# Optimization experiments

Measured on AMD Instinct MI355X. Metric: run time of the kernel, lower is better.

## Reference

```python
"""Two consecutive layers of a conditioned hybrid decoder trunk, one inference step for a prompt group and a sample group sharing all weights.

Layer l (both groups):
  h  = RMSNorm_pre(x) * (1 + scale1(c)) + shift1(c)
  one combined input projection of h -> [q | k | v | pool-in | B | C | h_conv | 3 branch gates]
  branch A: multi-scale trailing-mean pooling minus token (windows 2/4/8/16 on 4 channel groups), per-group linear map, per-channel scale, projection to D_MODEL
  branch B: W_b( B * causal_dwconv3( C * h_conv ) )
  branch C: dilated sliding-window attention, head groups (128,1),(512,4),(2048,16), keys gathered by stride, T5 relative bias;
            the three groups' per-head outputs are combined weighted by their softmax denominators, projected to D_MODEL
  merged = sum_i sigmoid(gate_i) * branch_i ; mix = merged @ W_o
  x = x + gate1(c) * RMSNorm_post(mix)
  ConvFFN: u = (RMSNorm_pre2(x)*(1+scale2)+shift2) @ W_up ; u = causal_dwconv3(u) ; f = gelu(u_gate)*u_val @ W_down
  x = x + gate2(c) * RMSNorm_post2(f)

Inputs: x_prompt (BATCH, SEQ, D_MODEL), x_sample (DEC_BATCH, DEC_SEQ, D_MODEL), c_prompt (BATCH, D_MODEL), c_sample (DEC_BATCH, D_MODEL),
  cache_kv_w128  (DEPTH, DEC_BATCH, min(128, PAST_LEN), 2, 4, 64)   k/v of head group (128,1), last positions
  cache_kv_w512  (DEPTH, DEC_BATCH, min(512, PAST_LEN), 2, 4, 64)
  cache_kv_w2048 (DEPTH, DEC_BATCH, min(2048, PAST_LEN), 2, 4, 64)
  state_pool     (DEPTH, DEC_BATCH, 15, 512)      last 15 pooling-input rows
  state_conv     (DEPTH, DEC_BATCH, 2, 512)       last 2 rows of C*h_conv
  state_ffn_conv (DEPTH, DEC_BATCH, 2, 2*D_FF)    last 2 up-projected FFN rows
  followed by the weights.
Returns (y_prompt (BATCH, SEQ, D_MODEL), y_sample (DEC_BATCH, DEC_SEQ, D_MODEL),
  kv128_p (DEPTH, BATCH, min(128,SEQ), 2, 4, 64), kv512_p (DEPTH, BATCH, min(512,SEQ), 2, 4, 64), kv2048_p (DEPTH, BATCH, min(2048,SEQ), 2, 4, 64),
  pool_p (DEPTH, BATCH, 15, 512), conv_p (DEPTH, BATCH, 2, 512), ffn_p (DEPTH, BATCH, 2, 2*D_FF),
  kv128_s, kv512_s, kv2048_s (DEPTH, DEC_BATCH, DEC_SEQ, 2, 4, 64) new k/v rows to append to each window buffer,
  pool_s (DEPTH, DEC_BATCH, 15, 512), conv_s (DEPTH, DEC_BATCH, 2, 512), ffn_s (DEPTH, DEC_BATCH, 2, 2*D_FF) updated states)
"""
import math
import jax, jax.numpy as jnp
from jax import lax
import numpy as np

D_MODEL = 2048
BATCH = 2
SEQ = 4096
DEPTH = 2
DEC_BATCH = 8
DEC_SEQ = 1
PAST_LEN = 16384

HEAD_DIM = 64
HEADS_PER_GROUP = 4
ATTN_GROUPS = ((128, 1), (512, 4), (2048, 16))
N_ATTN_GROUPS = len(ATTN_GROUPS)
N_HEADS = N_ATTN_GROUPS * HEADS_PER_GROUP
ATTN_WIDTH = N_HEADS * HEAD_DIM
ATTN_OUT = HEADS_PER_GROUP * HEAD_DIM
N_DIL_KEYS = 128
N_BUCKETS = 32
MAX_DISTANCE = 2048
ATTN_SCALE = HEAD_DIM ** -0.5
POOL_WINDOWS = (2, 4, 8, 16)
POOL_GROUP = D_MODEL // 16
POOL_WIDTH = len(POOL_WINDOWS) * POOL_GROUP
POOL_STATE = max(POOL_WINDOWS) - 1
CONV_CH = D_MODEL // 4
CONV_K = 3
D_FF = 5632
FFN_CONV_K = 3
N_BRANCH = 3
N_IN = 3 * ATTN_WIDTH + POOL_WIDTH + 3 * CONV_CH + N_BRANCH * D_MODEL
SPLITS = (ATTN_WIDTH, 2 * ATTN_WIDTH, 3 * ATTN_WIDTH,
          3 * ATTN_WIDTH + POOL_WIDTH,
          3 * ATTN_WIDTH + POOL_WIDTH + CONV_CH,
          3 * ATTN_WIDTH + POOL_WIDTH + 2 * CONV_CH,
          3 * ATTN_WIDTH + POOL_WIDTH + 3 * CONV_CH)
N_MOD = 6
EPS = 1e-6
NEG_INF = -1e30


def rms_norm(x, g):
    xf = x.astype(jnp.float32)
    y = xf * lax.rsqrt(jnp.mean(xf * xf, axis=-1, keepdims=True) + EPS)
    return (y * g.astype(jnp.float32)).astype(x.dtype)


def causal_dwconv(u_ext, w):
    k = w.shape[0]
    n = u_ext.shape[1] - (k - 1)
    return sum(u_ext[:, i:i + n] * w[i] for i in range(k))


def group_rel_bias(rel_bias):
    n = np.arange(N_DIL_KEYS + 1)
    max_exact = N_BUCKETS // 2
    out = []
    for g, (_, d) in enumerate(ATTN_GROUPS):
        dist = n * d
        large = max_exact + (np.log(np.maximum(dist, 1) / max_exact) / math.log(MAX_DISTANCE / max_exact)
                             * (N_BUCKETS - max_exact)).astype(np.int32)
        bucket = np.where(dist < max_exact, dist, np.minimum(large, N_BUCKETS - 1))
        out.append(rel_bias[bucket, g * HEADS_PER_GROUP:(g + 1) * HEADS_PER_GROUP].T)
    return jnp.stack(out)


def dilated_band_attention(q, k, v, bias, dilation):
    b, s, h, dh = q.shape
    n = N_DIL_KEYS
    L = s // dilation
    nb = -(-L // n)
    lp = nb * n

    def split(t):
        t = t.reshape(b, L, dilation, h, dh).transpose(0, 2, 1, 3, 4)
        return jnp.pad(t, ((0, 0), (0, 0), (0, lp - L), (0, 0), (0, 0)))

    def kblocks(t):
        t = jnp.pad(split(t), ((0, 0), (0, 0), (n, 0), (0, 0), (0, 0))).reshape(b, dilation, nb + 1, n, h, dh)
        return jnp.concatenate([t[:, :, :-1], t[:, :, 1:]], axis=3)

    qs = split(q).reshape(b, dilation, nb, n, h, dh)
    kb, vb = kblocks(k), kblocks(v)
    a_idx = np.arange(n)[:, None]
    c_idx = np.arange(2 * n)[None, :]
    dist = a_idx + n - c_idx
    band = (dist >= 0) & (dist <= n)
    key_idx = np.arange(nb)[:, None] * n - n + np.arange(2 * n)[None, :]
    valid = band[None] & (key_idx >= 0)[:, None, :]
    bias_qk = bias[:, np.clip(dist, 0, n)].astype(jnp.float32)
    s_ = jnp.einsum('brnqhd,brnkhd->brnhqk', qs, kb, preferred_element_type=jnp.float32) * ATTN_SCALE
    s_ = jnp.where(valid[None, None, :, None], s_ + bias_qk, NEG_INF)
    m = jnp.max(s_, axis=-1, keepdims=True)
    p = jnp.exp(s_ - m)
    l = jnp.sum(p, axis=-1, keepdims=True)
    o = jnp.einsum('brnhqk,brnkhd->brnqhd', (p / l).astype(v.dtype), vb)
    lse = (m + jnp.log(l))[..., 0]
    o = o.reshape(b, dilation, lp, h, dh)[:, :, :L].transpose(0, 2, 1, 3, 4).reshape(b, s, h, dh)
    lse = lse.transpose(0, 1, 2, 4, 3).reshape(b, dilation, lp, h)[:, :, :L].transpose(0, 2, 1, 3).reshape(b, s, h)
    return o, lse


def dilated_cache_attention(q, k_ext, v_ext, bias, dilation, n_past):
    t = q.shape[1]
    idx = n_past + np.arange(t)[:, None] - dilation * np.arange(N_DIL_KEYS + 1)[None, :]
    valid = idx >= 0
    idx = np.maximum(idx, 0)
    kg, vg = k_ext[:, idx], v_ext[:, idx]
    s_ = jnp.einsum('bthd,btnhd->bhtn', q, kg, preferred_element_type=jnp.float32) * ATTN_SCALE
    s_ = jnp.where(valid[None, None], s_ + bias[:, None, :].astype(jnp.float32), NEG_INF)
    m = jnp.max(s_, axis=-1, keepdims=True)
    p = jnp.exp(s_ - m)
    l = jnp.sum(p, axis=-1, keepdims=True)
    o = jnp.einsum('bhtn,btnhd->bthd', (p / l).astype(v_ext.dtype), vg)
    lse = (m + jnp.log(l))[..., 0].transpose(0, 2, 1)
    return o, lse


def combine_groups(outs, lses):
    o = jnp.stack(outs, axis=2)
    wgt = jax.nn.softmax(jnp.stack(lses, axis=2), axis=2)
    return jnp.einsum('btgh,btghd->bthd', wgt.astype(o.dtype), o)


def pool_prompt(p):
    _, s, _ = p.shape
    cs = jnp.pad(jnp.cumsum(p.astype(jnp.float32), axis=1), ((0, 0), (1, 0), (0, 0)))
    t = np.arange(s)
    means = []
    for gi, w in enumerate(POOL_WINDOWS):
        lo = np.maximum(t + 1 - w, 0)
        cg = cs[..., gi * POOL_GROUP:(gi + 1) * POOL_GROUP]
        cnt = (t + 1 - lo).astype(np.float32)
        means.append((cg[:, t + 1] - cg[:, lo]) / cnt[None, :, None])
    return jnp.concatenate(means, axis=-1) - p.astype(jnp.float32)


def pool_step(state, p):
    ext = jnp.concatenate([state, p], axis=1)
    cs = jnp.pad(jnp.cumsum(ext.astype(jnp.float32), axis=1), ((0, 0), (1, 0), (0, 0)))
    m = POOL_STATE + np.arange(p.shape[1])
    means = []
    for gi, w in enumerate(POOL_WINDOWS):
        cg = cs[..., gi * POOL_GROUP:(gi + 1) * POOL_GROUP]
        means.append((cg[:, m + 1] - cg[:, m + 1 - w]) / w)
    return jnp.concatenate(means, axis=-1) - p.astype(jnp.float32), ext[:, -POOL_STATE:]


def run_layer(x, c, lw, bias_g, hist):
    (norm_g, w_ada, b_ada, w_in, w_attn_br, w_pool_grp, pool_scale, w_pool_br,
     conv_w, w_conv_br, w_o, w_up, ffn_conv_w, w_down) = lw
    nb, t, _ = x.shape
    mod = (jax.nn.silu(c) @ w_ada + b_ada).reshape(nb, N_MOD, 1, D_MODEL)
    h = rms_norm(x, norm_g[0]) * (1 + mod[:, 1]) + mod[:, 0]
    q, k, v, p, gb, gc, hc, gl = jnp.split(h @ w_in, SPLITS, axis=-1)
    hs = (nb, t, N_ATTN_GROUPS, HEADS_PER_GROUP, HEAD_DIM)
    q, k, v = q.reshape(hs), k.reshape(hs), v.reshape(hs)
    u = gc * hc
    outs, lses = [], []
    if hist is None:
        for g, (_, d) in enumerate(ATTN_GROUPS):
            o, lse = dilated_band_attention(q[:, :, g], k[:, :, g], v[:, :, g], bias_g[g], d)
            outs.append(o)
            lses.append(lse)
        new_kv = [jnp.stack([k[:, -min(w, t):, g], v[:, -min(w, t):, g]], axis=2)
                  for g, (w, _) in enumerate(ATTN_GROUPS)]
        pm = pool_prompt(p)
        new_pool = p[:, -POOL_STATE:]
        u_ext = jnp.pad(u, ((0, 0), (CONV_K - 1, 0), (0, 0)))
    else:
        kv_caches, pool_state, conv_state, ffn_state = hist
        for g, (_, d) in enumerate(ATTN_GROUPS):
            cache = kv_caches[g]
            k_ext = jnp.concatenate([cache[:, :, 0], k[:, :, g]], axis=1)
            v_ext = jnp.concatenate([cache[:, :, 1], v[:, :, g]], axis=1)
            o, lse = dilated_cache_attention(q[:, :, g], k_ext, v_ext, bias_g[g], d, cache.shape[1])
            outs.append(o)
            lses.append(lse)
        new_kv = [jnp.stack([k[:, :, g], v[:, :, g]], axis=2) for g in range(N_ATTN_GROUPS)]
        pm, new_pool = pool_step(pool_state, p)
        u_ext = jnp.concatenate([conv_state, u], axis=1)
    br_c = combine_groups(outs, lses).reshape(nb, t, ATTN_OUT) @ w_attn_br
    pg = pm.astype(x.dtype).reshape(nb, t, len(POOL_WINDOWS), POOL_GROUP)
    pz = jnp.einsum('btgc,gce->btge', pg, w_pool_grp).reshape(nb, t, POOL_WIDTH)
    br_a = (pz * pool_scale) @ w_pool_br
    br_b = (gb * causal_dwconv(u_ext, conv_w)) @ w_conv_br
    new_conv = u_ext[:, -(CONV_K - 1):]
    gates = jax.nn.sigmoid(gl.reshape(nb, t, N_BRANCH, D_MODEL))
    merged = gates[:, :, 0] * br_a + gates[:, :, 1] * br_b + gates[:, :, 2] * br_c
    x = x + mod[:, 2] * rms_norm(merged @ w_o, norm_g[1])
    h2 = rms_norm(x, norm_g[2]) * (1 + mod[:, 4]) + mod[:, 3]
    up = h2 @ w_up
    if hist is None:
        up_ext = jnp.pad(up, ((0, 0), (FFN_CONV_K - 1, 0), (0, 0)))
    else:
        up_ext = jnp.concatenate([hist[3], up], axis=1)
    uc = causal_dwconv(up_ext, ffn_conv_w)
    f = (jax.nn.gelu(uc[..., :D_FF], approximate=True) * uc[..., D_FF:]) @ w_down
    new_ffn = up_ext[:, -(FFN_CONV_K - 1):]
    x = x + mod[:, 5] * rms_norm(f, norm_g[3])
    return x, (new_kv[0], new_kv[1], new_kv[2], new_pool, new_conv, new_ffn)


def setup_inputs(seed: int = 0) -> dict:
    key = jax.random.key(seed)
    ks = jax.random.split(key, 24)
    f32 = jnp.float32
    nrm = lambda k, shape, scale: jax.random.normal(k, shape, f32) * scale
    lc = [min(w, PAST_LEN) for w, _ in ATTN_GROUPS]
    return {
        'x_prompt': nrm(ks[0], (BATCH, SEQ, D_MODEL), 1.0),
        'x_sample': nrm(ks[1], (DEC_BATCH, DEC_SEQ, D_MODEL), 1.0),
        'c_prompt': nrm(ks[2], (BATCH, D_MODEL), 1.0),
        'c_sample': nrm(ks[3], (DEC_BATCH, D_MODEL), 1.0),
        'cache_kv_w128': nrm(ks[4], (DEPTH, DEC_BATCH, lc[0], 2, HEADS_PER_GROUP, HEAD_DIM), 1.0),
        'cache_kv_w512': nrm(ks[5], (DEPTH, DEC_BATCH, lc[1], 2, HEADS_PER_GROUP, HEAD_DIM), 1.0),
        'cache_kv_w2048': nrm(ks[6], (DEPTH, DEC_BATCH, lc[2], 2, HEADS_PER_GROUP, HEAD_DIM), 1.0),
        'state_pool': nrm(ks[7], (DEPTH, DEC_BATCH, POOL_STATE, POOL_WIDTH), 1.0),
        'state_conv': nrm(ks[8], (DEPTH, DEC_BATCH, CONV_K - 1, CONV_CH), 1.0),
        'state_ffn_conv': nrm(ks[9], (DEPTH, DEC_BATCH, FFN_CONV_K - 1, 2 * D_FF), 1.0),
        'rel_bias': nrm(ks[10], (N_BUCKETS, N_HEADS), 0.5),
        'norm_g': 1.0 + nrm(ks[11], (DEPTH, 4, D_MODEL), 0.02),
        'w_ada': nrm(ks[12], (DEPTH, D_MODEL, N_MOD * D_MODEL), 0.5 * D_MODEL ** -0.5),
        'b_ada': nrm(ks[13], (DEPTH, N_MOD * D_MODEL), 0.01),
        'w_in': nrm(ks[14], (DEPTH, D_MODEL, N_IN), D_MODEL ** -0.5),
        'w_attn_br': nrm(ks[15], (DEPTH, ATTN_OUT, D_MODEL), ATTN_OUT ** -0.5),
        'w_pool_grp': nrm(ks[16], (DEPTH, len(POOL_WINDOWS), POOL_GROUP, POOL_GROUP), POOL_GROUP ** -0.5),
        'pool_scale': 1.0 + nrm(ks[17], (DEPTH, POOL_WIDTH), 0.1),
        'w_pool_br': nrm(ks[18], (DEPTH, POOL_WIDTH, D_MODEL), POOL_WIDTH ** -0.5),
        'conv_w': nrm(ks[19], (DEPTH, CONV_K, CONV_CH), CONV_K ** -0.5),
        'w_conv_br': nrm(ks[20], (DEPTH, CONV_CH, D_MODEL), CONV_CH ** -0.5),
        'w_o': nrm(ks[21], (DEPTH, D_MODEL, D_MODEL), D_MODEL ** -0.5),
        'w_up': nrm(ks[22], (DEPTH, D_MODEL, 2 * D_FF), D_MODEL ** -0.5),
        'ffn_conv_w': nrm(jax.random.fold_in(ks[23], 1), (DEPTH, FFN_CONV_K, 2 * D_FF), FFN_CONV_K ** -0.5),
        'w_down': nrm(jax.random.fold_in(ks[23], 2), (DEPTH, D_FF, D_MODEL), D_FF ** -0.5),
    }


def reference(x_prompt, x_sample, c_prompt, c_sample, cache_kv_w128, cache_kv_w512, cache_kv_w2048,
              state_pool, state_conv, state_ffn_conv, rel_bias, norm_g, w_ada, b_ada, w_in, w_attn_br,
              w_pool_grp, pool_scale, w_pool_br, conv_w, w_conv_br, w_o, w_up, ffn_conv_w, w_down):
    bias_g = group_rel_bias(rel_bias)
    yp, ys = x_prompt, x_sample
    st_p, st_s = [], []
    for l in range(DEPTH):
        lw = (norm_g[l], w_ada[l], b_ada[l], w_in[l], w_attn_br[l], w_pool_grp[l], pool_scale[l],
              w_pool_br[l], conv_w[l], w_conv_br[l], w_o[l], w_up[l], ffn_conv_w[l], w_down[l])
        yp, sp = run_layer(yp, c_prompt, lw, bias_g, None)
        hist = ((cache_kv_w128[l], cache_kv_w512[l], cache_kv_w2048[l]), state_pool[l], state_conv[l], state_ffn_conv[l])
        ys, ss = run_layer(ys, c_sample, lw, bias_g, hist)
        st_p.append(sp)
        st_s.append(ss)
    kv128_p, kv512_p, kv2048_p, pool_p, conv_p, ffn_p = [jnp.stack([s[i] for s in st_p]) for i in range(6)]
    kv128_s, kv512_s, kv2048_s, pool_s, conv_s, ffn_s = [jnp.stack([s[i] for s in st_s]) for i in range(6)]
    return (yp, ys, kv128_p, kv512_p, kv2048_p, pool_p, conv_p, ffn_p,
            kv128_s, kv512_s, kv2048_s, pool_s, conv_s, ffn_s)
```

## Files before the change

### kernel.hip

```cpp
#include <hip/hip_runtime.h>
#include <cstdint>
#include <cstdio>
#include <cmath>

#ifndef PROBE_RP
#define PROBE_RP 0
#define PROBE_RC 0
#endif
#ifndef MK_PER_PHASE
#define MK_PER_PHASE 0
#endif

#define LAS __attribute__((address_space(3)))
#define GAS __attribute__((address_space(1)))

namespace pg8 {
typedef unsigned short bf16_t;
typedef short bf16x8 __attribute__((ext_vector_type(8)));
typedef float f32x4 __attribute__((ext_vector_type(4)));
typedef unsigned u32x4 __attribute__((ext_vector_type(4)));
typedef unsigned u32x2 __attribute__((ext_vector_type(2)));
constexpr int BM = 256, BK = 64, HALF = 128, HTB = HALF * BK * 2, STAGE_BYTES = 8 * HTB, NXCD = 8, WGM = 8;

__host__ __device__ __forceinline__ int lds_byte(int r, int c) { const int st = (r >> 4) * 2 + (c >> 5), rr = r & 15, cc = c & 31, ob = rr * 64 + cc * 2; return st * 1024 + (ob ^ (((ob >> 9) & 1) << 5)); }
__host__ __device__ __forceinline__ void stage_rc(int b, int& R, int& C) { const int st = b / 1024, sb = b % 1024, swz = sb ^ (((sb >> 9) & 1) << 5); R = (st >> 1) * 16 + swz / 64; C = (st & 1) * 32 + (swz % 64) / 2; }
__host__ __device__ __forceinline__ int perm32(int rho) { const int n = rho >> 4, i = rho & 15; return 8 * (i >> 2) + 4 * n + (i & 3); }

struct Unit { int pm, pn, seg, nt; const char* a; const char* b; };
struct Gemm { const bf16_t* A; const bf16_t* Bt; int M, N, K, lda, ldb; };

__device__ __forceinline__ void tile_of(int wgid, int nM, int nN, int& pm, int& pn) {
    const int nwg = nM * nN; { const int q = nwg / NXCD, r = nwg % NXCD, xcd = wgid % NXCD, off = wgid / NXCD; wgid = (xcd < r ? xcd * (q + 1) : r * (q + 1) + (xcd - r) * q) + off; }
    const int nig = WGM * nN, gid = wgid / nig, fm = gid * WGM, gsz = (nM - fm) < WGM ? (nM - fm) : WGM;
    pm = fm + ((wgid % nig) % gsz); pn = (wgid % nig) / gsz;
}
struct StaticOrder {
    int nM, nN, nwg, G, c, nt; const char* A; const char* B; size_t tA, tB;
    __device__ void init(const Gemm& g, int G_, int c_) { nM = g.M / BM; nN = g.N / BM; nwg = nM * nN; G = G_; c = c_; nt = g.K / BK; A = (const char*)g.A; B = (const char*)g.Bt; tA = (size_t)BM * g.lda * 2; tB = (size_t)BM * g.ldb * 2; }
    __device__ bool next(int i, Unit& u) const {
        const long L = (long)i * G + c; if (L >= nwg) return false;
        tile_of((int)L, nM, nN, u.pm, u.pn); u.seg = 0; u.nt = nt; u.a = A + (size_t)u.pm * tA; u.b = B + (size_t)u.pn * tB; return true;
    }
};
struct SegOrder {
    int pm, pn; const char* A; const char* B; size_t tA, tB;
    __device__ void init(const Gemm& g, int c_) { tile_of(c_, g.M / BM, g.N / BM, pm, pn); A = (const char*)g.A; B = (const char*)g.Bt; tA = (size_t)BM * g.lda * 2; tB = (size_t)BM * g.ldb * 2; }
    __device__ bool next(int i, Unit& u) const {
        if (i >= 3) return false;
        u.pm = pm; u.pn = pn; u.seg = i; u.nt = (i == 2) ? 4 : 8; u.a = A + (size_t)pm * tA + (size_t)i * 1024; u.b = B + (size_t)pn * tB + (size_t)i * 1024; return true;
    }
};

__device__ __forceinline__ unsigned cvt_pk_bf16(float lo, float hi) { unsigned r; asm volatile("v_cvt_pk_bf16_f32 %0, %1, %2" : "=v"(r) : "v"(lo), "v"(hi)); return r; }
__device__ __forceinline__ float bf_lo(unsigned w) { return __uint_as_float(w << 16); }
__device__ __forceinline__ float bf_hi(unsigned w) { return __uint_as_float(w & 0xffff0000u); }

constexpr int EPI_LDS_OFF = 131072 + 2048;
struct EpiBf16 {
    static constexpr bool PERM = true, KEEP_ACC = false;
    bf16_t* O; int ldc; LAS unsigned char* lds;
    __device__ __forceinline__ void operator()(const f32x4 (&acc)[2][2][4][2], const Unit& u, int wr, int wc, int fr, int fq) const {
        LAS unsigned char* sc = lds + EPI_LDS_OFF + (wr * 4 + wc) * 1280;
        const int lane = fq * 16 + fr, lr = lane >> 2, ls = lane & 3;
        LAS u32x4* wp = (LAS u32x4*)(sc + fr * 80 + fq * 16);
        const LAS u32x4* rp = (const LAS u32x4*)(sc + lr * 80 + ls * 16);
        const int row0 = u.pm * BM + wr * 64 + lr, col0 = u.pn * BM + wc * 32 + 8 * ls;
#pragma unroll
        for (int ai = 0; ai < 2; ++ai)
#pragma unroll
            for (int m = 0; m < 4; ++m) { bf16_t* rowp = O + (size_t)(row0 + ai * HALF + m * 16) * ldc + col0;
#pragma unroll
                for (int bj = 0; bj < 2; ++bj) { const f32x4 v0 = acc[ai][bj][m][0], v1 = acc[ai][bj][m][1];
                    u32x4 w; w.x = cvt_pk_bf16(v0[0], v0[1]); w.y = cvt_pk_bf16(v0[2], v0[3]); w.z = cvt_pk_bf16(v1[0], v1[1]); w.w = cvt_pk_bf16(v1[2], v1[3]);
                    *wp = w; const u32x4 t = *rp;
                    *(u32x4*)(rowp + bj * HALF) = t; } }
    }
};
struct EpiF32 {
    static constexpr bool PERM = false, KEEP_ACC = false;
    float* C; int ldc;
    __device__ __forceinline__ void operator()(const f32x4 (&acc)[2][2][4][2], const Unit& u, int wr, int wc, int fr, int fq) const {
        const int row0 = u.pm * BM + wr * 64 + fr, col0 = u.pn * BM + wc * 32 + 4 * fq;
#pragma unroll
        for (int ai = 0; ai < 2; ++ai)
#pragma unroll
            for (int m = 0; m < 4; ++m) { float* rowp = C + (size_t)(row0 + ai * HALF + m * 16) * ldc + col0;
#pragma unroll
                for (int bj = 0; bj < 2; ++bj)
#pragma unroll
                    for (int n = 0; n < 2; ++n) *(f32x4*)(rowp + bj * HALF + n * 16) = acc[ai][bj][m][n]; }
    }
};
struct EpiGate {
    static constexpr bool PERM = true, KEEP_ACC = true;
    const bf16_t* gl0; int ldg; bf16_t* MG;
    __device__ __forceinline__ void operator()(f32x4 (&acc)[2][2][4][2], const Unit& u, int wr, int wc, int fr, int fq) const {
        const int row0 = u.pm * BM + wr * 64 + fr, col0 = u.pn * BM + wc * 32 + 8 * fq, seg = u.seg;
        const bf16_t* gn = gl0 + 2048 * seg;
        const bf16_t* gd = gl0 + 2048 * (seg < 2 ? seg + 1 : seg);
#pragma unroll
        for (int ai = 0; ai < 2; ++ai) {
            u32x4 gw[4][2], hw[4][2];
#pragma unroll
            for (int m = 0; m < 4; ++m)
#pragma unroll
                for (int bj = 0; bj < 2; ++bj) { const size_t o = (size_t)(row0 + ai * HALF + m * 16) * ldg + col0 + bj * HALF;
                    gw[m][bj] = *(const u32x4*)(gn + o); hw[m][bj] = *(const u32x4*)(gd + o); }
#pragma unroll
            for (int m = 0; m < 4; ++m)
#pragma unroll
                for (int bj = 0; bj < 2; ++bj) { const int r = row0 + ai * HALF + m * 16, c = col0 + bj * HALF;
                    const u32x4 g4 = gw[m][bj], h4 = hw[m][bj];
                    float g[8], h[8];
                    g[0] = bf_lo(g4.x); g[1] = bf_hi(g4.x); g[2] = bf_lo(g4.y); g[3] = bf_hi(g4.y); g[4] = bf_lo(g4.z); g[5] = bf_hi(g4.z); g[6] = bf_lo(g4.w); g[7] = bf_hi(g4.w);
                    h[0] = bf_lo(h4.x); h[1] = bf_hi(h4.x); h[2] = bf_lo(h4.y); h[3] = bf_hi(h4.y); h[4] = bf_lo(h4.z); h[5] = bf_hi(h4.z); h[6] = bf_lo(h4.w); h[7] = bf_hi(h4.w);
                    float v[8];
#pragma unroll
                    for (int j = 0; j < 8; ++j) { const float num = (seg < 2) ? (1.0f + __expf(-h[j])) : 1.0f;
                        v[j] = acc[ai][bj][m][j >> 2][j & 3] * num * __builtin_amdgcn_rcpf(1.0f + __expf(-g[j])); acc[ai][bj][m][j >> 2][j & 3] = v[j]; }
                    if (seg == 2) { u32x4 w; w.x = cvt_pk_bf16(v[0], v[1]); w.y = cvt_pk_bf16(v[2], v[3]); w.z = cvt_pk_bf16(v[4], v[5]); w.w = cvt_pk_bf16(v[6], v[7]);
                        *(u32x4*)(MG + (size_t)r * 2048 + c) = w; } }
        }
    }
};

template <class Epi, bool ALIGN_EPI, class Sched>
__device__ __forceinline__ void gemm_phase(LAS unsigned char* lds, const int tid, const Gemm g, const Sched& S, const Epi& E) {
    const int wid = __builtin_amdgcn_readfirstlane(tid >> 6), lane = tid & 63, wr = wid >> 2, wc = wid & 3, fr = lane & 15, fq = lane >> 4;
    unsigned voffA[2], voffB[2];
#pragma unroll
    for (int i = 0; i < 2; ++i) { int R, C; stage_rc(tid * 16 + i * 8192, R, C); const int Rb = Epi::PERM ? ((R & ~31) + perm32(R & 31)) : R;
        voffA[i] = (unsigned)(R * g.lda + C) * 2u; voffB[i] = (unsigned)(Rb * g.ldb + C) * 2u; }
    const size_t kstep = (size_t)(BK * 2);
    const size_t hstepA = (size_t)HALF * g.lda * 2, hstepB = (size_t)HALF * g.ldb * 2;
    const unsigned ldsw = (unsigned)wid * 1024u;
    const int aoff = lds_byte(wr * 64 + fr, fq * 8), boff = lds_byte(wc * 32 + fr, fq * 8);
#define PG8_SA(b, h) (((b) * 2 + (h)) * HTB)
#define PG8_SB(b, h) ((4 + (b) * 2 + (h)) * HTB)
#define PG8_STAGE(bufoff, gbase, voff) do { _Pragma("unroll") for (int _i = 0; _i < 2; ++_i) \
        __builtin_amdgcn_global_load_lds((const unsigned*)((const char*)(gbase) + (voff)[_i]), (LAS unsigned*)(lds + (bufoff) + ldsw + _i * 8192), 16, 0, 0); } while (0)
#define PG8_LDA(dst, b, h) do { _Pragma("unroll") for (int m = 0; m < 4; ++m) _Pragma("unroll") for (int k = 0; k < 2; ++k) dst[m][k] = *(const LAS bf16x8*)(lds + PG8_SA(b, h) + aoff + m * 2048 + k * 1024); } while (0)
#define PG8_LDB(dst, b, h) do { _Pragma("unroll") for (int n = 0; n < 2; ++n) _Pragma("unroll") for (int k = 0; k < 2; ++k) dst[n][k] = *(const LAS bf16x8*)(lds + PG8_SB(b, h) + boff + n * 2048 + k * 1024); } while (0)
#define PG8_MMA(ai, bj, At, Bt) do { __builtin_amdgcn_s_setprio(1); _Pragma("unroll") for (int m = 0; m < 4; ++m) _Pragma("unroll") for (int n = 0; n < 2; ++n) _Pragma("unroll") for (int k = 0; k < 2; ++k) \
        acc[ai][bj][m][n] = __builtin_amdgcn_mfma_f32_16x16x32_bf16(Bt[n][k], At[m][k], acc[ai][bj][m][n], 0, 0, 0); __builtin_amdgcn_s_setprio(0); } while (0)
#define PG8_WAIT_V(n) asm volatile("s_waitcnt vmcnt(" #n ")" ::: "memory")
#define PG8_WAIT_L(n) asm volatile("s_waitcnt lgkmcnt(" #n ")" ::: "memory")
#define PG8_BAR __builtin_amdgcn_s_barrier()
#define PG8_SCHED __builtin_amdgcn_sched_barrier(0)
    Unit cur, nxt; int ui = 0;
    if (!S.next(0, cur)) return;
    f32x4 acc[2][2][4][2];
#pragma unroll
    for (int a = 0; a < 2; ++a)
#pragma unroll
        for (int b = 0; b < 2; ++b)
#pragma unroll
            for (int m = 0; m < 4; ++m)
#pragma unroll
                for (int n = 0; n < 2; ++n) acc[a][b][m][n] = (f32x4){0.f, 0.f, 0.f, 0.f};
    bf16x8 At[4][2], B0[2][2], B1[2][2];
    const char* cA = cur.a; const char* cB = cur.b;
    PG8_STAGE(PG8_SB(0, 0), cB, voffB); PG8_STAGE(PG8_SB(0, 1), cB + hstepB, voffB); PG8_STAGE(PG8_SA(0, 0), cA, voffA); PG8_STAGE(PG8_SA(0, 1), cA + hstepA, voffA);
    if (wr == 1) PG8_BAR;
    PG8_WAIT_V(2); PG8_BAR;
    PG8_STAGE(PG8_SB(1, 0), cB + kstep, voffB); PG8_STAGE(PG8_SA(1, 0), cA + kstep, voffA); PG8_STAGE(PG8_SB(1, 1), cB + hstepB + kstep, voffB);
    PG8_WAIT_V(6); PG8_BAR;
    for (;;) {
        const bool has_next = S.next(ui + 1, nxt);
        const char* nA = has_next ? nxt.a : cA; const char* nB = has_next ? nxt.b : cB;
        const int nt = cur.nt;
        for (int t = 0; t < nt; t += 2) {
            const bool last = (t == nt - 2);
            const char* a1 = cA + (size_t)(t + 1) * kstep;
            const char* a2 = last ? nA : cA + (size_t)(t + 2) * kstep; const char* b2 = last ? nB : cB + (size_t)(t + 2) * kstep;
            const char* a3 = a2 + kstep; const char* b3 = b2 + kstep;
            PG8_LDB(B0, 0, 0); PG8_LDB(B1, 0, 1); PG8_SCHED; PG8_LDA(At, 0, 0); PG8_STAGE(PG8_SA(1, 1), a1 + hstepA, voffA);
            PG8_WAIT_V(8); PG8_WAIT_L(0); PG8_BAR; PG8_MMA(0, 0, At, B0); PG8_MMA(0, 1, At, B1); PG8_BAR; PG8_SCHED;
            PG8_LDA(At, 0, 1); PG8_STAGE(PG8_SB(0, 0), b2, voffB); PG8_STAGE(PG8_SB(0, 1), b2 + hstepB, voffB); PG8_STAGE(PG8_SA(0, 0), a2, voffA);
            PG8_WAIT_V(8); PG8_WAIT_L(0); PG8_BAR; PG8_MMA(1, 0, At, B0); PG8_MMA(1, 1, At, B1); PG8_BAR; PG8_SCHED;
            PG8_LDB(B0, 1, 0); PG8_LDB(B1, 1, 1); PG8_SCHED; PG8_LDA(At, 1, 0); PG8_STAGE(PG8_SA(0, 1), a2 + hstepA, voffA);
            PG8_WAIT_V(8); PG8_WAIT_L(0); PG8_BAR; PG8_MMA(0, 0, At, B0); PG8_MMA(0, 1, At, B1); PG8_BAR; PG8_SCHED;
            PG8_LDA(At, 1, 1); PG8_STAGE(PG8_SB(1, 0), b3, voffB); PG8_STAGE(PG8_SB(1, 1), b3 + hstepB, voffB); PG8_STAGE(PG8_SA(1, 0), a3, voffA);
            PG8_WAIT_V(8); PG8_WAIT_L(0); PG8_BAR; PG8_MMA(1, 0, At, B0); PG8_MMA(1, 1, At, B1); PG8_BAR; PG8_SCHED;
        }
        if constexpr (ALIGN_EPI) { if (wr == 0) PG8_BAR; }
        E(acc, cur, wr, wc, fr, fq);
        if (!has_next) break;
        if constexpr (!Epi::KEEP_ACC) {
#pragma unroll
        for (int a = 0; a < 2; ++a)
#pragma unroll
            for (int b = 0; b < 2; ++b)
#pragma unroll
                for (int m = 0; m < 4; ++m)
#pragma unroll
                    for (int n = 0; n < 2; ++n) acc[a][b][m][n] = (f32x4){0.f, 0.f, 0.f, 0.f};
        }
        cur = nxt; cA = nA; cB = nB; ++ui;
        if constexpr (ALIGN_EPI) { if (wr == 1) PG8_BAR; }
    }
    PG8_WAIT_V(0);
    if constexpr (!ALIGN_EPI) { if (wr == 0) PG8_BAR; }
    PG8_BAR;
#undef PG8_SA
#undef PG8_SB
#undef PG8_STAGE
#undef PG8_LDA
#undef PG8_LDB
#undef PG8_MMA
#undef PG8_WAIT_V
#undef PG8_WAIT_L
#undef PG8_BAR
#undef PG8_SCHED
}
}

typedef unsigned short bf16;
typedef unsigned v4u __attribute__((ext_vector_type(4)));
typedef unsigned v2u __attribute__((ext_vector_type(2)));
typedef float f32x4 __attribute__((ext_vector_type(4)));

constexpr int D_MODEL = 2048, BATCH = 2, SEQ = 4096, DEPTH = 2, DEC_BATCH = 8;
constexpr int MP = BATCH * SEQ, MT = MP + DEC_BATCH, NB = BATCH + DEC_BATCH;
constexpr int N_IN = 10496, D_FF = 5632, N_UP = 2 * D_FF, N_MOD = 6, K_BR = 1280;
constexpr int OFF_Q = 0, OFF_K = 768, OFF_V = 1536, OFF_P = 2304, OFF_GB = 2816, OFF_GC = 3328, OFF_HC = 3840, OFF_GL = 4352;
constexpr float EPS = 1e-6f;
constexpr int NWAVES = 8, NTHREADS = 512;
constexpr int LDS_BYTES = 147456;

constexpr size_t al256(size_t x) { return (x + 255) & ~(size_t)255; }
constexpr size_t WS_CTL = 0, CTL_BYTES = 1u << 20;
constexpr size_t SZ_WTIN = (size_t)N_IN * D_MODEL * 2, SZ_WTBR = (size_t)D_MODEL * K_BR * 2, SZ_WTO = (size_t)D_MODEL * D_MODEL * 2, SZ_WTUP = (size_t)N_UP * D_MODEL * 2, SZ_WTDN = (size_t)D_MODEL * D_FF * 2;
constexpr size_t WS_WTIN = WS_CTL + CTL_BYTES;
constexpr size_t WS_WTBR = WS_WTIN + DEPTH * SZ_WTIN;
constexpr size_t WS_WTO = WS_WTBR + DEPTH * SZ_WTBR;
constexpr size_t WS_WTUP = WS_WTO + DEPTH * SZ_WTO;
constexpr size_t WS_WTDN = WS_WTUP + DEPTH * SZ_WTUP;
constexpr size_t WS_MOD = WS_WTDN + DEPTH * SZ_WTDN;
constexpr size_t WS_BIAS = WS_MOD + al256((size_t)DEPTH * NB * N_MOD * D_MODEL * 4);
constexpr size_t WS_H = WS_BIAS + 8192;
constexpr size_t WS_Y = WS_H + al256((size_t)MT * D_MODEL * 2);
constexpr size_t WS_A2 = WS_Y + al256((size_t)MT * N_UP * 2);
constexpr size_t WS_T = WS_A2 + al256((size_t)MT * K_BR * 2);
constexpr size_t WS_MG = WS_T + al256((size_t)MT * D_MODEL * 4);
constexpr size_t WS_ACT = WS_MG + al256((size_t)MT * D_MODEL * 2);
constexpr size_t WS_XS = WS_ACT + al256((size_t)MT * D_FF * 2);
constexpr size_t WS_OG = WS_XS + al256((size_t)DEC_BATCH * D_MODEL * 4);
constexpr size_t WS_LSE = WS_OG + al256((size_t)MT * 768 * 2);
constexpr size_t WS_XB = WS_LSE + al256((size_t)MT * 12 * 4);
constexpr size_t WS_PM = WS_XB + al256((size_t)MP * D_MODEL * 2);
constexpr size_t WS_END = WS_PM + al256((size_t)8 * DEPTH * NB * N_MOD * D_MODEL * 4);

struct BucketTab { unsigned char b[3][132]; unsigned pad; };
struct Params {
    const float *x_prompt, *x_sample, *c_prompt, *c_sample, *c128, *c512, *c2048, *state_pool, *state_conv, *state_ffn, *rel_bias, *norm_g, *w_ada, *b_ada, *w_in,
        *w_attn_br, *w_pool_grp, *pool_scale, *w_pool_br, *conv_w, *w_conv_br, *w_o, *w_up, *ffn_conv_w, *w_down;
    float* out; unsigned char* ws;
    BucketTab tab;
    int ph_lo, ph_hi, rp, rc;
};

constexpr int PARAM_LDS_OFF = 131072 + 1024;
struct PL {
    LAS const unsigned char* b;
    __device__ __forceinline__ const float* ldp(int off) const { const LAS unsigned* q = (const LAS unsigned*)(b + off);
        const unsigned lo = __builtin_amdgcn_readfirstlane(q[0]), hi = __builtin_amdgcn_readfirstlane(q[1]); return (const float*)(const GAS float*)(((unsigned long long)hi << 32) | lo); }
#define PL_F(name) __device__ __forceinline__ const float* name() const { return ldp((int)offsetof(Params, name)); }
    PL_F(x_prompt)
    PL_F(x_sample)
    PL_F(c_prompt)
    PL_F(c_sample)
    PL_F(c128)
    PL_F(c512)
    PL_F(c2048)
    PL_F(state_pool)
    PL_F(state_conv)
    PL_F(state_ffn)
    PL_F(rel_bias)
    PL_F(norm_g)
    PL_F(w_ada)
    PL_F(b_ada)
    PL_F(w_in)
    PL_F(w_attn_br)
    PL_F(w_pool_grp)
    PL_F(pool_scale)
    PL_F(w_pool_br)
    PL_F(conv_w)
    PL_F(w_conv_br)
    PL_F(w_o)
    PL_F(w_up)
    PL_F(ffn_conv_w)
    PL_F(w_down)
#undef PL_F
    __device__ __forceinline__ int bucket(int g, int n) const { return (int)b[(int)offsetof(Params, tab) + g * 132 + n]; }
};
constexpr size_t O_YP = 0, O_YS = O_YP + (size_t)MP * D_MODEL;
constexpr size_t O_KVP0 = O_YS + (size_t)DEC_BATCH * D_MODEL;
constexpr size_t O_KVP1 = O_KVP0 + (size_t)DEPTH * BATCH * 128 * 512;
constexpr size_t O_KVP2 = O_KVP1 + (size_t)DEPTH * BATCH * 512 * 512;
constexpr size_t O_POOLP = O_KVP2 + (size_t)DEPTH * BATCH * 2048 * 512;
constexpr size_t O_CONVP = O_POOLP + (size_t)DEPTH * BATCH * 15 * 512;
constexpr size_t O_FFNP = O_CONVP + (size_t)DEPTH * BATCH * 2 * 512;
constexpr size_t O_KVS0 = O_FFNP + (size_t)DEPTH * BATCH * 2 * N_UP;
constexpr size_t O_KVS1 = O_KVS0 + (size_t)DEPTH * DEC_BATCH * 512;
constexpr size_t O_KVS2 = O_KVS1 + (size_t)DEPTH * DEC_BATCH * 512;
constexpr size_t O_POOLS = O_KVS2 + (size_t)DEPTH * DEC_BATCH * 512;
constexpr size_t O_CONVS = O_POOLS + (size_t)DEPTH * DEC_BATCH * 15 * 512;
constexpr size_t O_FFNS = O_CONVS + (size_t)DEPTH * DEC_BATCH * 2 * 512;
constexpr size_t O_END = O_FFNS + (size_t)DEPTH * DEC_BATCH * 2 * N_UP;

__device__ __forceinline__ float bf2f(bf16 v) { return __uint_as_float((unsigned)v << 16); }
__device__ __forceinline__ unsigned f2bf(float f) { unsigned u = __float_as_uint(f); return (u + 0x7fffu + ((u >> 16) & 1u)) >> 16; }
__device__ __forceinline__ unsigned pk2(float lo, float hi) { return pg8::cvt_pk_bf16(lo, hi); }
__device__ __forceinline__ float blo(unsigned w) { return __uint_as_float(w << 16); }
__device__ __forceinline__ float bhi(unsigned w) { return __uint_as_float(w & 0xffff0000u); }
__device__ __forceinline__ void unpack8(const v4u w, float (&f)[8]) { f[0] = blo(w.x); f[1] = bhi(w.x); f[2] = blo(w.y); f[3] = bhi(w.y); f[4] = blo(w.z); f[5] = bhi(w.z); f[6] = blo(w.w); f[7] = bhi(w.w); }
__device__ __forceinline__ v4u pack8(const float (&f)[8]) { v4u w; w.x = pk2(f[0], f[1]); w.y = pk2(f[2], f[3]); w.z = pk2(f[4], f[5]); w.w = pk2(f[6], f[7]); return w; }
typedef __bf16 bf16x2_t __attribute__((ext_vector_type(2)));
__device__ __forceinline__ float dot2bf(unsigned a, unsigned b, float acc) { return __builtin_amdgcn_fdot2_f32_bf16(__builtin_bit_cast(bf16x2_t, a), __builtin_bit_cast(bf16x2_t, b), acc, false); }
__device__ __forceinline__ float dot8(const v4u a, const v4u b, float acc) { acc = dot2bf(a.x, b.x, acc); acc = dot2bf(a.y, b.y, acc); acc = dot2bf(a.z, b.z, acc); return dot2bf(a.w, b.w, acc); }
__device__ __forceinline__ float wave_sum(float v) {
#pragma unroll
    for (int o = 1; o < 64; o <<= 1) v += __shfl_xor(v, o);
    return v; }
__device__ __forceinline__ float wave_max(float v) {
#pragma unroll
    for (int o = 1; o < 64; o <<= 1) v = fmaxf(v, __shfl_xor(v, o));
    return v; }
#define LDS_FENCE() asm volatile("s_waitcnt lgkmcnt(0)" ::: "memory")
__device__ __forceinline__ float reduce8(const float (&a)[8], int lane) {
    float b[4], c2[2], d;
    const bool h32 = (lane & 32) != 0, h16 = (lane & 16) != 0, h8 = (lane & 8) != 0;
#pragma unroll
    for (int i = 0; i < 4; ++i) { const float snd = h32 ? a[i] : a[i + 4], kep = h32 ? a[i + 4] : a[i]; b[i] = kep + __shfl_xor(snd, 32); }
#pragma unroll
    for (int i = 0; i < 2; ++i) { const float snd = h16 ? b[i] : b[i + 2], kep = h16 ? b[i + 2] : b[i]; c2[i] = kep + __shfl_xor(snd, 16); }
    { const float snd = h8 ? c2[0] : c2[1], kep = h8 ? c2[1] : c2[0]; d = kep + __shfl_xor(snd, 8); }
    d += __shfl_xor(d, 4); d += __shfl_xor(d, 2); d += __shfl_xor(d, 1);
    return d;
}
__device__ __forceinline__ float sigmoidf_(float x) { float e = __expf(-x); asm volatile("" : "+v"(e)); return __builtin_amdgcn_rcpf(1.0f + e); }
__device__ __forceinline__ float gelu_tanh(float x) {
    const float z = x * fmaf(-0.1029432396f, x * x, -2.3022081981f);
    return x * __builtin_amdgcn_rcpf(1.0f + __builtin_amdgcn_exp2f(z)); }

__device__ __forceinline__ int up_perm(int n) { return n < D_FF ? 256 * (n >> 7) + (n & 127) : 256 * ((n - D_FF) >> 7) + 128 + ((n - D_FF) & 127); }
__device__ __forceinline__ int up_unperm(int r) { return ((r >> 7) & 1) * D_FF + 128 * (r >> 8) + (r & 127); }
template <int N> __device__ __forceinline__ float dpp_ror(float x) { return __int_as_float(__builtin_amdgcn_mov_dpp(__float_as_int(x), 0x120 + N, 0xf, 0xf, false)); }
struct EpiFfn {
    static constexpr bool PERM = true, KEEP_ACC = false;
    bf16* ACT; bf16* UP; const float* fw;
    __device__ __forceinline__ void operator()(const f32x4 (&acc)[2][2][4][2], const pg8::Unit& u, int wr, int wc, int fr, int fq) const {
        const int row0 = u.pm * 256 + wr * 64 + fr, j0 = u.pn * 128 + wc * 32 + 8 * fq;
        v2u keep[2][4];
        f32x4 wga[2][3], wva[2][3];
#pragma unroll
        for (int n = 0; n < 2; ++n)
#pragma unroll
            for (int t = 0; t < 3; ++t) { wga[n][t] = *(const f32x4*)(fw + (size_t)t * N_UP + j0 + 4 * n); wva[n][t] = *(const f32x4*)(fw + (size_t)t * N_UP + D_FF + j0 + 4 * n); }
#pragma unroll
        for (int n = 0; n < 2; ++n) {
            const int j = j0 + 4 * n;
            f32x4 wg[3], wv[3];
#pragma unroll
            for (int t = 0; t < 3; ++t) { wg[t] = wga[n][t]; wv[t] = wva[n][t]; }
#pragma unroll
            for (int ai = 0; ai < 2; ++ai) {
                f32x4 g1p = (f32x4){0.f, 0.f, 0.f, 0.f}, g2p = g1p, v1p = g1p, v2p = g1p;
#pragma unroll
                for (int m = 0; m < 4; ++m) {
                    const f32x4 g = acc[ai][0][m][n], v = acc[ai][1][m][n];
                    f32x4 g1, g2, v1, v2, o;
#pragma unroll
                    for (int e = 0; e < 4; ++e) { g1[e] = dpp_ror<1>(g[e]); g2[e] = dpp_ror<2>(g[e]); v1[e] = dpp_ror<1>(v[e]); v2[e] = dpp_ror<2>(v[e]); }
                    {
                        const f32x4 pg1 = fr >= 1 ? g1 : g1p, pg2 = fr >= 2 ? g2 : g2p, pv1 = fr >= 1 ? v1 : v1p, pv2 = fr >= 2 ? v2 : v2p;
                        const f32x4 cg = wg[2] * g + wg[1] * pg1 + wg[0] * pg2, cv = wv[2] * v + wv[1] * pv1 + wv[0] * pv2;
                        const f32x4 z = cg * (cg * cg * (-0.1029432396f) + (-2.3022081981f));
                        f32x4 d;
#pragma unroll
                        for (int e = 0; e < 4; ++e) d[e] = __builtin_amdgcn_exp2f(z[e]);
                        d = d + 1.0f;
#pragma unroll
                        for (int e = 0; e < 4; ++e) d[e] = __builtin_amdgcn_rcpf(d[e]);
                        o = cg * d * cv; }
                    const int r = row0 + 128 * ai + 16 * m;
                    v2u pk; pk.x = pg8::cvt_pk_bf16(o[0], o[1]); pk.y = pg8::cvt_pk_bf16(o[2], o[3]);
                    if (n == 0) keep[ai][m] = pk;
                    else if (!(m == 0 && fr < 2)) { v4u w; w.x = keep[ai][m].x; w.y = keep[ai][m].y; w.z = pk.x; w.w = pk.y; *(v4u*)(ACT + (size_t)r * D_FF + j0) = w; }
                    if ((m == 0 && fr < 2) || (m == 3 && fr >= 14)) {
                        v2u rg, rv; rg.x = pg8::cvt_pk_bf16(g[0], g[1]); rg.y = pg8::cvt_pk_bf16(g[2], g[3]); rv.x = pg8::cvt_pk_bf16(v[0], v[1]); rv.y = pg8::cvt_pk_bf16(v[2], v[3]);
                        *(v2u*)(UP + (size_t)r * N_UP + j) = rg; *(v2u*)(UP + (size_t)r * N_UP + D_FF + j) = rv; }
                    g1p = g1; g2p = g2; v1p = v1; v2p = v2;
                }
            }
        }
    }
};
struct StBf16Up { bf16* O; __device__ __forceinline__ void operator()(int n, int r, float v) const { O[(size_t)r * N_UP + up_unperm(n)] = (bf16)f2bf(v); } };

struct Ctx {
    LAS unsigned char* lds; int tid, lane, wave, gw, NGW, bid, G;
};
struct StBf16 { bf16* O; int ld; __device__ __forceinline__ void operator()(int n, int r, float v) const { O[(size_t)r * ld + n] = (bf16)f2bf(v); } };
struct StF32 { float* O; int ld; __device__ __forceinline__ void operator()(int n, int r, float v) const { O[(size_t)r * ld + n] = v; } };

struct TItem { const float* src; bf16* dst; int N, ldt; };
__device__ __forceinline__ TItem titem_desc(const PL p, unsigned char* ws, int it) {
    constexpr int I_IN = (D_MODEL / 64) * (N_IN / 32), I_O = (D_MODEL / 64) * (D_MODEL / 32), I_UP = (D_MODEL / 64) * (N_UP / 32), I_DN = (D_FF / 64) * (D_MODEL / 32),
                  I_CV = (512 / 64) * (D_MODEL / 32), I_AT = (256 / 64) * (D_MODEL / 32), I_L = I_IN + I_O + I_UP + I_DN + I_CV + I_AT;
    const int l = it / I_L; int r = it % I_L;
    const float* W; bf16* WT; int N, ldt, koff = 0, k0, n0;
    if (r < I_IN) { W = p.w_in() + (size_t)l * D_MODEL * N_IN; N = N_IN; WT = (bf16*)(ws + WS_WTIN + l * SZ_WTIN); ldt = D_MODEL; k0 = 64 * (r / (N_IN / 32)); n0 = 32 * (r % (N_IN / 32)); }
    else if ((r -= I_IN) < I_O) { W = p.w_o() + (size_t)l * D_MODEL * D_MODEL; N = D_MODEL; WT = (bf16*)(ws + WS_WTO + l * SZ_WTO); ldt = D_MODEL; k0 = 64 * (r / (D_MODEL / 32)); n0 = 32 * (r % (D_MODEL / 32)); }
    else if ((r -= I_O) < I_UP) { W = p.w_up() + (size_t)l * D_MODEL * N_UP; N = N_UP; WT = (bf16*)(ws + WS_WTUP + l * SZ_WTUP); ldt = D_MODEL; k0 = 64 * (r / (N_UP / 32)); n0 = 32 * (r % (N_UP / 32)); }
    else if ((r -= I_UP) < I_DN) { W = p.w_down() + (size_t)l * D_FF * D_MODEL; N = D_MODEL; WT = (bf16*)(ws + WS_WTDN + l * SZ_WTDN); ldt = D_FF; k0 = 64 * (r / (D_MODEL / 32)); n0 = 32 * (r % (D_MODEL / 32)); }
    else if ((r -= I_DN) < I_CV) { W = p.w_conv_br() + (size_t)l * 512 * D_MODEL; N = D_MODEL; WT = (bf16*)(ws + WS_WTBR + l * SZ_WTBR); ldt = K_BR; koff = 512; k0 = 64 * (r / (D_MODEL / 32)); n0 = 32 * (r % (D_MODEL / 32)); }
    else { r -= I_CV; W = p.w_attn_br() + (size_t)l * 256 * D_MODEL; N = D_MODEL; WT = (bf16*)(ws + WS_WTBR + l * SZ_WTBR); ldt = K_BR; koff = 1024; k0 = 64 * (r / (D_MODEL / 32)); n0 = 32 * (r % (D_MODEL / 32)); }
    const int nrow = (N == N_UP) ? up_perm(n0) : n0;
    TItem t; t.src = W + (size_t)k0 * N + n0; t.dst = WT + (size_t)nrow * ldt + koff + k0; t.N = N; t.ldt = ldt; return t;
}
constexpr int N_TITEMS = DEPTH * ((D_MODEL / 64) * (N_IN / 32) + (D_MODEL / 64) * (D_MODEL / 32) + (D_MODEL / 64) * (N_UP / 32) + (D_FF / 64) * (D_MODEL / 32) + (512 / 64) * (D_MODEL / 32) + (256 / 64) * (D_MODEL / 32));
__device__ __forceinline__ void titem_load(const TItem& t, int lane, f32x4 (&v)[8]) {
    const float* s = t.src + (size_t)(8 * (lane >> 3)) * t.N + 4 * (lane & 7);
#pragma unroll
    for (int j = 0; j < 8; ++j) v[j] = __builtin_nontemporal_load((const f32x4*)(s + (size_t)j * t.N));
}
__device__ __forceinline__ void titem_store(const TItem& t, int lane, const f32x4 (&v)[8]) {
    bf16* d = t.dst + (size_t)(4 * (lane & 7)) * t.ldt + 8 * (lane >> 3);
#pragma unroll
    for (int e = 0; e < 4; ++e) { v4u o; o.x = pk2(v[0][e], v[1][e]); o.y = pk2(v[2][e], v[3][e]); o.z = pk2(v[4][e], v[5][e]); o.w = pk2(v[6][e], v[7][e]);
        *(v4u*)(d + (size_t)e * t.ldt) = o; }
}

__device__ __forceinline__ void phase_A(const PL p, const Ctx& c, unsigned char* ws) {
    { LAS float* scs = (LAS float*)c.lds;
      LAS float* red = (LAS float*)(c.lds + 10240);
      float* PM = (float*)(ws + WS_PM);
      for (int item = c.bid; item < DEPTH * 48 * 8; item += c.G) {
        const int layer = item / 384, ksl = (item % 384) / 48, cg = item % 48, c4 = c.lane & 7, ks = c.lane >> 3, k0 = ksl * 256;
        __syncthreads();
        for (int i = c.tid; i < NB * 256; i += NTHREADS) { const int b = i >> 8, k = k0 + (i & 255);
            const float v = (b < BATCH) ? p.c_prompt()[b * D_MODEL + k] : p.c_sample()[(b - BATCH) * D_MODEL + k]; scs[i] = v / (1.0f + __expf(-v)); }
        __syncthreads();
        const float* W = p.w_ada() + (size_t)layer * D_MODEL * (N_MOD * D_MODEL) + (size_t)(k0 + ks) * (N_MOD * D_MODEL) + cg * 256 + c.wave * 32 + 4 * c4;
        f32x4 acc[NB];
#pragma unroll
        for (int b = 0; b < NB; ++b) acc[b] = (f32x4){0.f, 0.f, 0.f, 0.f};
        for (int i0 = 0; i0 < 32; i0 += 8) {
            f32x4 w[8];
#pragma unroll
            for (int i = 0; i < 8; ++i) w[i] = __builtin_nontemporal_load((const f32x4*)(W + (size_t)((i0 + i) * 8) * (N_MOD * D_MODEL)));
#pragma unroll
            for (int i = 0; i < 8; ++i) { const int kk = (i0 + i) * 8 + ks;
#pragma unroll
                for (int b = 0; b < NB; ++b) acc[b] = acc[b] + w[i] * scs[b * 256 + kk]; }
        }
#pragma unroll
        for (int b = 0; b < NB; ++b) *(LAS f32x4*)(red + ((c.wave * 8 + ks) * NB + b) * 32 + 4 * c4) = acc[b];
        __syncthreads();
        for (int i = c.tid; i < NB * 256; i += NTHREADS) { const int b = i >> 8, col = i & 255, w = col >> 5, cc = col & 31; float sm = 0.f;
#pragma unroll
            for (int k8 = 0; k8 < 8; ++k8) sm += red[((w * 8 + k8) * NB + b) * 32 + cc];
            PM[((size_t)(ksl * DEPTH + layer) * NB + b) * (N_MOD * D_MODEL) + cg * 256 + col] = sm; }
      }
      __syncthreads(); }
    for (int it = c.gw; it < N_TITEMS; it += c.NGW) {
        const TItem t0 = titem_desc(p, ws, it);
        f32x4 v0[8];
        titem_load(t0, c.lane, v0);
        titem_store(t0, c.lane, v0);
    }
    for (int it = c.gw; it < DEPTH * 2048; it += c.NGW) {
        const int l = it / 2048, kc = (it % 2048) / 32, nb = it % 32, k0 = kc * 8, g = k0 >> 7, c0 = k0 & 127, n = nb * 64 + c.lane;
        const float* wpg = p.w_pool_grp() + (size_t)l * 4 * 128 * 128 + (size_t)(g * 128 + c0) * 128;
        const float* ps = p.pool_scale() + (size_t)l * 512 + g * 128;
        const float* wpb = p.w_pool_br() + (size_t)l * 512 * D_MODEL + (size_t)(g * 128) * D_MODEL + n;
        float acc[8];
#pragma unroll
        for (int j = 0; j < 8; ++j) acc[j] = 0.f;
        for (int e0 = 0; e0 < 128; e0 += 16) {
            float wb[16];
#pragma unroll
            for (int u = 0; u < 16; ++u) wb[u] = wpb[(size_t)(e0 + u) * D_MODEL];
#pragma unroll
            for (int u = 0; u < 16; ++u) { const float w = wb[u] * ps[e0 + u];
#pragma unroll
                for (int j = 0; j < 8; ++j) acc[j] = fmaf(wpg[j * 128 + e0 + u], w, acc[j]); }
        }
        *(v4u*)((bf16*)(ws + WS_WTBR + l * SZ_WTBR) + (size_t)n * K_BR + k0) = pack8(acc);
    }
    if (c.bid == 0) { float* biasT = (float*)(ws + WS_BIAS);
        for (int i = c.tid; i < 3 * 4 * 129; i += NTHREADS) { const int g = i / (4 * 129), h = (i / 129) % 4, n = i % 129; biasT[i] = p.rel_bias()[p.bucket(g, n) * 12 + g * 4 + h]; } }
}

__device__ __forceinline__ void modsum_phase(const PL p, const Ctx& c, unsigned char* ws) {
    const float* PM = (const float*)(ws + WS_PM); float* mod = (float*)(ws + WS_MOD);
    constexpr int NTOT = DEPTH * NB * N_MOD * D_MODEL;
    for (int i = c.gw * 64 + c.lane; i < NTOT; i += c.NGW * 64) {
        float v[8];
#pragma unroll
        for (int s8 = 0; s8 < 8; ++s8) v[s8] = PM[(size_t)s8 * NTOT + i];
        const int layer = i / (NB * N_MOD * D_MODEL), col = i % (N_MOD * D_MODEL);
        mod[i] = ((v[0] + v[1]) + (v[2] + v[3])) + ((v[4] + v[5]) + (v[6] + v[7])) + p.b_ada()[(size_t)layer * (N_MOD * D_MODEL) + col]; }
}

__device__ __forceinline__ void rownorm_phase(const Ctx& c, const float* xin_p, const bf16* xin_pb, const float* xin_s, const bf16* y, const float* g_post, const float* mod_y, int i_gate,
                                              float* xout_p, bf16* xout_pb, float* xout_s, const float* g_pre, const float* mod_h, int i_shift, int i_scale, bf16* H) {
    for (int row = c.gw; row < MT; row += c.NGW) {
        int lane_ = c.lane; asm volatile("" : "+v"(lane_));
        const int cr = row < MP ? row / SEQ : BATCH + (row - MP);
        f32x4 x[8];
        if (row < MP && xin_pb) {
            const v2u* xb = (const v2u*)(xin_pb + (size_t)row * D_MODEL) + lane_;
#pragma unroll
            for (int j = 0; j < 8; ++j) { const v2u w = xb[64 * j]; x[j] = (f32x4){blo(w.x), bhi(w.x), blo(w.y), bhi(w.y)}; }
        } else {
            const f32x4* xr = (const f32x4*)(row < MP ? xin_p + (size_t)row * D_MODEL : xin_s + (size_t)(row - MP) * D_MODEL) + lane_;
#pragma unroll
            for (int j = 0; j < 8; ++j) x[j] = xr[64 * j];
        }
        if (y) {
            const v2u* yr = (const v2u*)(y + (size_t)row * D_MODEL) + lane_;
            const f32x4* gp = (const f32x4*)g_post + lane_;
            const f32x4* gt = (const f32x4*)(mod_y + (size_t)cr * (N_MOD * D_MODEL) + (size_t)i_gate * D_MODEL) + lane_;
            f32x4 v[8], gpv[8], gtv[8]; float ss = 0.f;
#pragma unroll
            for (int j = 0; j < 8; ++j) { const v2u yw = yr[64 * j]; v[j] = (f32x4){blo(yw.x), bhi(yw.x), blo(yw.y), bhi(yw.y)}; gpv[j] = gp[64 * j]; gtv[j] = gt[64 * j]; }
#pragma unroll
            for (int j = 0; j < 8; ++j) ss += (v[j].x * v[j].x + v[j].y * v[j].y) + (v[j].z * v[j].z + v[j].w * v[j].w);
            const float rstd = 1.0f / sqrtf(wave_sum(ss) * (1.0f / D_MODEL) + EPS);
#pragma unroll
            for (int j = 0; j < 8; ++j) x[j] = x[j] + gtv[j] * (v[j] * rstd * gpv[j]);
        }
        asm volatile("" ::: "memory");
        f32x4 g2[8], shv[8], slv[8];
        if (g_pre) {
            const f32x4* gp = (const f32x4*)g_pre + lane_;
            const f32x4* sh = (const f32x4*)(mod_h + (size_t)cr * (N_MOD * D_MODEL) + (size_t)i_shift * D_MODEL) + lane_;
            const f32x4* sl = (const f32x4*)(mod_h + (size_t)cr * (N_MOD * D_MODEL) + (size_t)i_scale * D_MODEL) + lane_;
#pragma unroll
            for (int j = 0; j < 8; ++j) { g2[j] = gp[64 * j]; shv[j] = sh[64 * j]; slv[j] = sl[64 * j]; }
        }
        if (y) {
            if (row < MP && xout_pb) { v2u* xo = (v2u*)(xout_pb + (size_t)row * D_MODEL) + lane_;
#pragma unroll
                for (int j = 0; j < 8; ++j) { v2u w; w.x = pk2(x[j].x, x[j].y); w.y = pk2(x[j].z, x[j].w); xo[64 * j] = w;
                    x[j] = (f32x4){blo(w.x), bhi(w.x), blo(w.y), bhi(w.y)}; }
            } else { f32x4* xo = (f32x4*)(row < MP ? xout_p + (size_t)row * D_MODEL : xout_s + (size_t)(row - MP) * D_MODEL) + lane_;
#pragma unroll
                for (int j = 0; j < 8; ++j) xo[64 * j] = x[j]; } }
        if (g_pre) {
            float ss = 0.f;
#pragma unroll
            for (int j = 0; j < 8; ++j) ss += (x[j].x * x[j].x + x[j].y * x[j].y) + (x[j].z * x[j].z + x[j].w * x[j].w);
            const float rstd = 1.0f / sqrtf(wave_sum(ss) * (1.0f / D_MODEL) + EPS);
            v2u* ho = (v2u*)(H + (size_t)row * D_MODEL) + lane_;
#pragma unroll
            for (int j = 0; j < 8; ++j) { const f32x4 hv = x[j] * rstd * g2[j] * (slv[j] + 1.0f) + shv[j]; v2u w; w.x = pk2(hv.x, hv.y); w.y = pk2(hv.z, hv.w); ho[64 * j] = w; }
        }
    }
}

template <class F>
__device__ __forceinline__ void gemv8(const Ctx& c, int fw, int nfw, const bf16* A8, int lda, int K, const bf16* Bt, int ldb, int N, const F f) {
    const int kc = K / 8;
    for (int n = fw; n < N; n += nfw) {
        float acc[8];
#pragma unroll
        for (int r = 0; r < 8; ++r) acc[r] = 0.f;
        const bf16* br = Bt + (size_t)n * ldb;
        for (int ch = c.lane; ch < kc; ch += 64) { const v4u b = *(const v4u*)(br + ch * 8);
            v4u a[8];
#pragma unroll
            for (int r = 0; r < 8; ++r) a[r] = *(const v4u*)(A8 + (size_t)r * lda + ch * 8);
#pragma unroll
            for (int r = 0; r < 8; ++r) acc[r] = dot8(a[r], b, acc[r]); }
        const float v = reduce8(acc, c.lane);
        if ((c.lane & 7) == 0) f(n, ((c.lane >> 5) & 1) * 4 + ((c.lane >> 4) & 1) * 2 + ((c.lane >> 3) & 1), v);
    }
}
__device__ __forceinline__ void gemv8_branch(const Ctx& c, const bf16* A8  , const bf16* Bt  , const bf16* Y1s  , bf16* MGs) {
    constexpr int kc = K_BR / 8;
    for (int n = c.gw; n < D_MODEL; n += c.NGW) {
        float acc[3][8];
#pragma unroll
        for (int s = 0; s < 3; ++s)
#pragma unroll
            for (int r = 0; r < 8; ++r) acc[s][r] = 0.f;
        const bf16* br = Bt + (size_t)n * K_BR;
#pragma unroll
        for (int s = 0; s < 3; ++s) { const int ch = c.lane + 64 * s;
            if (ch < kc) { const v4u b = *(const v4u*)(br + ch * 8);
                v4u a[8];
#pragma unroll
                for (int r = 0; r < 8; ++r) a[r] = *(const v4u*)(A8 + (size_t)r * K_BR + ch * 8);
#pragma unroll
                for (int r = 0; r < 8; ++r) acc[s][r] = dot8(a[r], b, acc[s][r]); } }
        const float v0 = reduce8(acc[0], c.lane), v1 = reduce8(acc[1], c.lane), v2 = reduce8(acc[2], c.lane);
        const int rr = ((c.lane >> 5) & 1) * 4 + ((c.lane >> 4) & 1) * 2 + ((c.lane >> 3) & 1);
        if ((c.lane & 7) == 0) { const bf16* gl = Y1s + (size_t)rr * N_IN + OFF_GL + n;
            const float m = sigmoidf_(bf2f(gl[0])) * v0 + sigmoidf_(bf2f(gl[D_MODEL])) * v1 + sigmoidf_(bf2f(gl[2 * D_MODEL])) * v2;
            MGs[(size_t)rr * D_MODEL + n] = (bf16)f2bf(m); }
    }
}

typedef short bf16x8_t __attribute__((ext_vector_type(8)));
typedef short s16x4_t __attribute__((ext_vector_type(4)));
typedef float f32x4_t __attribute__((ext_vector_type(4)));
constexpr int AT_RS = 160;
constexpr int AT_K = 0, AT_V = 256 * AT_RS, AT_BIAS = 2 * 256 * AT_RS;
__device__ __forceinline__ s16x4_t vtr(const LAS unsigned char* p) { return __builtin_bit_cast(s16x4_t, __builtin_amdgcn_ds_read_tr16_b64_v4i16((LAS s16x4_t*)p)); }
struct AttnPre { v4u kv[4], vv[4]; float bias; bf16x8_t q0, q1; };
__device__ __forceinline__ void attn_prefetch(const bf16* Y, const float* biasT, int item, int tid, AttnPre& P) {
    const int lane = tid & 63, w = __builtin_amdgcn_readfirstlane(tid >> 6);
    const int b = item / 384, g = (item / 128) % 3, h = (item / 32) % 4, idx = item % 32;
    const int dil = (g == 0) ? 1 : (g == 1 ? 4 : 16), nbc = 32 / dil, r = idx / nbc, i0 = (idx % nbc) * 128;
    const int co = g * 256 + h * 64;
    const bf16* Yb = Y + (size_t)b * SEQ * N_IN;
#pragma unroll
    for (int ps = 0; ps < 4; ++ps) { const int rowl = ps * 64 + (tid >> 3), ch = tid & 7, ik = i0 - 128 + rowl;
        P.kv[ps] = (v4u){0u, 0u, 0u, 0u}; P.vv[ps] = (v4u){0u, 0u, 0u, 0u};
        if (ik >= 0) { const bf16* src = Yb + (size_t)(ik * dil + r) * N_IN + co + ch * 8; P.kv[ps] = *(const v4u*)(src + OFF_K); P.vv[ps] = *(const v4u*)(src + OFF_V); } }
    P.bias = (tid < 129) ? biasT[(g * 4 + h) * 129 + tid] : 0.f;
    const int a = lane & 15, quad = lane >> 4, tq = (i0 + 16 * w + a) * dil + r;
    const bf16* qp = Yb + (size_t)tq * N_IN + OFF_Q + co + 8 * quad; P.q0 = *(const bf16x8_t*)qp; P.q1 = *(const bf16x8_t*)(qp + 32);
}
__device__ __forceinline__ void attn_block_items(const bf16* Y, const float* biasT, bf16* OG, float* LSE, int first, int step, int nitems, LAS unsigned char* lds, int tid) {
  if (first >= nitems) return;
  AttnPre P;
  attn_prefetch(Y, biasT, first, tid, P);
  for (int item = first;;) {
    const int lane = tid & 63, w = __builtin_amdgcn_readfirstlane(tid >> 6);
    const int b = item / 384, g = (item / 128) % 3, h = (item / 32) % 4, idx = item % 32;
    const int dil = (g == 0) ? 1 : (g == 1 ? 4 : 16), nbc = 32 / dil, r = idx / nbc, i0 = (idx % nbc) * 128;
#pragma unroll
    for (int ps = 0; ps < 4; ++ps) { const int rowl = ps * 64 + (tid >> 3), ch = tid & 7;
        *(LAS v4u*)(lds + AT_K + rowl * AT_RS + ch * 16) = P.kv[ps]; *(LAS v4u*)(lds + AT_V + rowl * AT_RS + ch * 16) = P.vv[ps]; }
    if (tid < 129) ((LAS float*)(lds + AT_BIAS))[tid] = P.bias;
    bf16x8_t qf[2]; qf[0] = P.q0; qf[1] = P.q1;
    __syncthreads();
    const int nxt = item + step;
    if (nxt < nitems) attn_prefetch(Y, biasT, nxt, tid, P);
    const int a = lane & 15, quad = lane >> 4;
    const int tq = (i0 + 16 * w + a) * dil + r;
    f32x4_t sc[9];
#pragma unroll
    for (int j = 0; j < 9; ++j) { const LAS unsigned char* kp = lds + AT_K + (16 * w + 16 * j + a) * AT_RS + 16 * quad;
        const bf16x8_t k0 = *(const LAS bf16x8_t*)kp, k1 = *(const LAS bf16x8_t*)(kp + 64);
        f32x4_t acc = (f32x4_t){0.f, 0.f, 0.f, 0.f};
        acc = __builtin_amdgcn_mfma_f32_16x16x32_bf16(k0, qf[0], acc, 0, 0, 0);
        acc = __builtin_amdgcn_mfma_f32_16x16x32_bf16(k1, qf[1], acc, 0, 0, 0);
        sc[j] = acc; }
    const LAS float* sb = (const LAS float*)(lds + AT_BIAS);
    float m = -1e30f;
#pragma unroll
    for (int j = 0; j < 9; ++j)
#pragma unroll
        for (int e = 0; e < 4; ++e) { const int kk = 16 * j + 4 * quad + e, dist = a + 128 - kk, ik = i0 + 16 * w - 128 + kk;
            const bool valid = (dist >= 0) && (dist <= 128) && (ik >= 0);
            const int dc = dist < 0 ? 0 : (dist > 128 ? 128 : dist);
            const float s = valid ? sc[j][e] * 0.125f + sb[dc] : -1e30f;
            sc[j][e] = s; m = fmaxf(m, s); }
    m = fmaxf(m, __shfl_xor(m, 16)); m = fmaxf(m, __shfl_xor(m, 32));
    float l = 0.f;
#pragma unroll
    for (int j = 0; j < 9; ++j)
#pragma unroll
        for (int e = 0; e < 4; ++e) { const float pv = (sc[j][e] > -1e29f) ? __expf(sc[j][e] - m) : 0.f; sc[j][e] = pv; l += pv; }
    l += __shfl_xor(l, 16); l += __shfl_xor(l, 32);
    f32x4_t oacc[4];
#pragma unroll
    for (int dt = 0; dt < 4; ++dt) oacc[dt] = (f32x4_t){0.f, 0.f, 0.f, 0.f};
    const LAS unsigned char* vbase = lds + AT_V + (16 * w + 4 * quad + ((lane & 15) >> 2)) * AT_RS + 8 * (lane & 3);
#pragma unroll
    for (int ss = 0; ss < 5; ++ss) {
        v4u pw; pw.x = pk2(sc[2 * ss][0], sc[2 * ss][1]); pw.y = pk2(sc[2 * ss][2], sc[2 * ss][3]);
        if (ss < 4) { pw.z = pk2(sc[2 * ss + 1][0], sc[2 * ss + 1][1]); pw.w = pk2(sc[2 * ss + 1][2], sc[2 * ss + 1][3]); } else { pw.z = 0u; pw.w = 0u; }
        const bf16x8_t pb = __builtin_bit_cast(bf16x8_t, pw);
#pragma unroll
        for (int dt = 0; dt < 4; ++dt) {
            const s16x4_t lo = vtr(vbase + (32 * ss) * AT_RS + 32 * dt);
            s16x4_t hi = (s16x4_t){0, 0, 0, 0};
            if (ss < 4) hi = vtr(vbase + (32 * ss + 16) * AT_RS + 32 * dt);
            bf16x8_t va; va[0] = lo[0]; va[1] = lo[1]; va[2] = lo[2]; va[3] = lo[3]; va[4] = hi[0]; va[5] = hi[1]; va[6] = hi[2]; va[7] = hi[3];
            oacc[dt] = __builtin_amdgcn_mfma_f32_16x16x32_bf16(va, pb, oacc[dt], 0, 0, 0);
        }
    }
    const float il = 1.0f / l;
    bf16* op = OG + ((size_t)(b * SEQ + tq) * 3 + g) * 256 + h * 64 + 4 * quad;
#pragma unroll
    for (int dt = 0; dt < 4; ++dt) { v2u o; o.x = pk2(oacc[dt][0] * il, oacc[dt][1] * il); o.y = pk2(oacc[dt][2] * il, oacc[dt][3] * il); *(v2u*)(op + 16 * dt) = o; }
    if (quad == 0) LSE[((size_t)(b * SEQ + tq) * 3 + g) * 4 + h] = m + __logf(l);
    __syncthreads();
    if (nxt >= nitems) break;
    item = nxt;
  }
}
__device__ __forceinline__ void attn_combine_phase(const Ctx& c, const bf16* OG, const float* LSE, bf16* A2) {
    const int h = c.lane >> 4, d4 = (c.lane & 15) * 4;
    for (int tok = c.gw; tok < MT; tok += c.NGW) {
        const float l0 = LSE[(size_t)tok * 12 + h], l1 = LSE[(size_t)tok * 12 + 4 + h], l2 = LSE[(size_t)tok * 12 + 8 + h];
        const float mm = fmaxf(l0, fmaxf(l1, l2));
        const float w0 = __expf(l0 - mm), w1 = __expf(l1 - mm), w2 = __expf(l2 - mm), iw = 1.0f / (w0 + w1 + w2);
        const bf16* op = OG + (size_t)tok * 768 + h * 64 + d4;
        const v2u a0 = *(const v2u*)op, a1 = *(const v2u*)(op + 256), a2 = *(const v2u*)(op + 512);
        v2u o;
        o.x = pk2((w0 * blo(a0.x) + w1 * blo(a1.x) + w2 * blo(a2.x)) * iw, (w0 * bhi(a0.x) + w1 * bhi(a1.x) + w2 * bhi(a2.x)) * iw);
        o.y = pk2((w0 * blo(a0.y) + w1 * blo(a1.y) + w2 * blo(a2.y)) * iw, (w0 * bhi(a0.y) + w1 * bhi(a1.y) + w2 * bhi(a2.y)) * iw);
        *(v2u*)(A2 + (size_t)tok * K_BR + 1024 + h * 64 + d4) = o;
    }
}
__device__ __forceinline__ void attn_sample_item(const PL p, const bf16* Y, const float* biasT, bf16* OG, float* LSE, int layer, int bs, int h, int g, LAS float* ps, int lane) {
    const int row = MP + bs;
    const int dil = (g == 0) ? 1 : (g == 1 ? 4 : 16), Lc = 128 * dil;
    const float* cache = (g == 0 ? p.c128() : (g == 1 ? p.c512() : p.c2048())) + (size_t)(layer * DEC_BATCH + bs) * Lc * 512;
    const int co = g * 256 + h * 64;
    float q[64];
    { const v4u* qp = (const v4u*)(Y + (size_t)row * N_IN + OFF_Q + co);
#pragma unroll
      for (int i = 0; i < 8; ++i) { float f[8]; unpack8(qp[i], f);
#pragma unroll
          for (int e = 0; e < 8; ++e) q[8 * i + e] = f[e]; } }
    float s[3];
#pragma unroll
    for (int j = 0; j < 3; ++j) { const int n = lane + 64 * j; s[j] = -1e30f;
        if (n <= 128) { float d = 0.f;
            if (n == 0) { const v4u* kp = (const v4u*)(Y + (size_t)row * N_IN + OFF_K + co);
#pragma unroll
                for (int i = 0; i < 8; ++i) { float f[8]; unpack8(kp[i], f);
#pragma unroll
                    for (int e = 0; e < 8; ++e) d = fmaf(q[8 * i + e], f[e], d); } }
            else { const f32x4* kp = (const f32x4*)(cache + (size_t)(Lc - n * dil) * 512 + h * 64);
#pragma unroll
                for (int i = 0; i < 16; ++i) { const f32x4 kv = kp[i]; d = fmaf(q[4 * i], kv.x, d); d = fmaf(q[4 * i + 1], kv.y, d); d = fmaf(q[4 * i + 2], kv.z, d); d = fmaf(q[4 * i + 3], kv.w, d); } }
            s[j] = d * 0.125f + biasT[(g * 4 + h) * 129 + n]; } }
    const float m = wave_max(fmaxf(s[0], fmaxf(s[1], s[2])));
    float pj[3], l = 0.f;
#pragma unroll
    for (int j = 0; j < 3; ++j) { pj[j] = (s[j] > -1e29f) ? __expf(s[j] - m) : 0.f; l += pj[j]; }
    l = wave_sum(l);
    LDS_FENCE();
#pragma unroll
    for (int j = 0; j < 3; ++j) ps[lane + 64 * j] = pj[j];
    LDS_FENCE();
    const int d4 = 4 * (lane & 15), kq = lane >> 4;
    f32x4 o = (f32x4){0.f, 0.f, 0.f, 0.f};
    const float* vb = cache + (size_t)Lc * 512 + 256 + h * 64 + d4;
#pragma unroll 8
    for (int i = 0; i < 32; ++i) { const int n = 4 * i + kq + 1; const f32x4 vv = *(const f32x4*)(vb - (long)n * dil * 512); o = o + vv * ps[n]; }
    if (kq == 0) { const v2u w = *(const v2u*)(Y + (size_t)row * N_IN + OFF_V + co + d4); const float p0 = ps[0];
        o.x = fmaf(p0, blo(w.x), o.x); o.y = fmaf(p0, bhi(w.x), o.y); o.z = fmaf(p0, blo(w.y), o.z); o.w = fmaf(p0, bhi(w.y), o.w); }
#pragma unroll
    for (int e = 0; e < 4; ++e) { float t = o[e]; t += __shfl_xor(t, 16); t += __shfl_xor(t, 32); o[e] = t; }
    const float il = 1.0f / l;
    if (kq == 0) { v2u w; w.x = pk2(o.x * il, o.y * il); w.y = pk2(o.z * il, o.w * il); *(v2u*)(OG + ((size_t)row * 3 + g) * 256 + h * 64 + d4) = w; }
    if (lane == 0) LSE[((size_t)row * 3 + g) * 4 + h] = m + __logf(l);
    LDS_FENCE();
}
__device__ __forceinline__ void poolconv_row(const PL p, const bf16* Y, bf16* A2, int layer, int row, int lane) {
    const bf16* yr = Y + (size_t)row * N_IN;
    const int c0 = lane * 8, w = 2 << (lane >> 4);
    float cur[8], s[8];
    unpack8(*(const v4u*)(yr + OFF_P + c0), cur);
#pragma unroll
    for (int j = 0; j < 8; ++j) s[j] = cur[j];
    float inv;
    if (row < MP) { const int t = row % SEQ, cnt = (t + 1 < w) ? (t + 1) : w;
        for (int i = 1; i < cnt; ++i) { float f[8]; unpack8(*(const v4u*)(yr - (size_t)i * N_IN + OFF_P + c0), f);
#pragma unroll
            for (int j = 0; j < 8; ++j) s[j] += f[j]; }
        inv = 1.0f / (float)cnt;
    } else { const float* st = p.state_pool() + (size_t)(layer * DEC_BATCH + (row - MP)) * 15 * 512 + c0;
        for (int i = 1; i < w; ++i) { const f32x4 a = *(const f32x4*)(st + (size_t)(15 - i) * 512), b = *(const f32x4*)(st + (size_t)(15 - i) * 512 + 4);
            s[0] += a.x; s[1] += a.y; s[2] += a.z; s[3] += a.w; s[4] += b.x; s[5] += b.y; s[6] += b.z; s[7] += b.w; }
        inv = 1.0f / (float)w; }
    float pm[8];
#pragma unroll
    for (int j = 0; j < 8; ++j) pm[j] = s[j] * inv - cur[j];
    float gb[8], gc[8], hc[8], u0[8], u1[8], u2[8];
    unpack8(*(const v4u*)(yr + OFF_GB + c0), gb); unpack8(*(const v4u*)(yr + OFF_GC + c0), gc); unpack8(*(const v4u*)(yr + OFF_HC + c0), hc);
#pragma unroll
    for (int j = 0; j < 8; ++j) { u0[j] = gc[j] * hc[j]; u1[j] = 0.f; u2[j] = 0.f; }
    if (row < MP) { const int t = row % SEQ;
        if (t >= 1) { unpack8(*(const v4u*)(yr - N_IN + OFF_GC + c0), gc); unpack8(*(const v4u*)(yr - N_IN + OFF_HC + c0), hc);
#pragma unroll
            for (int j = 0; j < 8; ++j) u1[j] = gc[j] * hc[j]; }
        if (t >= 2) { unpack8(*(const v4u*)(yr - 2 * N_IN + OFF_GC + c0), gc); unpack8(*(const v4u*)(yr - 2 * N_IN + OFF_HC + c0), hc);
#pragma unroll
            for (int j = 0; j < 8; ++j) u2[j] = gc[j] * hc[j]; }
    } else { const float* st = p.state_conv() + (size_t)(layer * DEC_BATCH + (row - MP)) * 2 * 512 + c0;
#pragma unroll
        for (int j = 0; j < 8; ++j) { u2[j] = st[j]; u1[j] = st[512 + j]; } }
    const float* cw = p.conv_w() + (size_t)layer * 3 * 512 + c0;
    float cb[8];
#pragma unroll
    for (int j = 0; j < 8; ++j) cb[j] = gb[j] * (u2[j] * cw[j] + u1[j] * cw[512 + j] + u0[j] * cw[1024 + j]);
    *(v4u*)(A2 + (size_t)row * K_BR + c0) = pack8(pm);
    *(v4u*)(A2 + (size_t)row * K_BR + 512 + c0) = pack8(cb);
}
__device__ __forceinline__ void mixer_phase(const PL p, const Ctx& c, int layer, unsigned char* ws, float* outp) {
    const bf16* Y = (const bf16*)(ws + WS_Y); bf16* A2 = (bf16*)(ws + WS_A2); const float* biasT = (const float*)(ws + WS_BIAS);
    LAS float* ps = (LAS float*)(c.lds + c.wave * 1024);
    float* out = outp;
    const int gtid = c.gw * 64 + c.lane, gsz = c.NGW * 64;
    { constexpr int NQ = BATCH * (128 + 512 + 2048) * 64;
      for (int q0 = gtid; q0 < NQ; q0 += 4 * gsz) {
          v4u v[4]; float* dst[4];
#pragma unroll
          for (int u = 0; u < 4; ++u) { const int q = q0 + u * gsz; dst[u] = nullptr;
              if (q < NQ) { const int pidx = q >> 6, ch = q & 63, b = pidx / 2688, pp = pidx % 2688, g = pp < 128 ? 0 : (pp < 640 ? 1 : 2), j = pp - (g == 0 ? 0 : (g == 1 ? 128 : 640)), w = 128 << (2 * g);
                  v[u] = *(const v4u*)(Y + (size_t)(b * SEQ + SEQ - w + j) * N_IN + ((ch >> 5) ? OFF_V : OFF_K) + g * 256 + (ch & 31) * 8);
                  dst[u] = out + (g == 0 ? O_KVP0 : (g == 1 ? O_KVP1 : O_KVP2)) + (size_t)layer * (BATCH * w * 512) + ((size_t)(b * w + j) * 512 + ch * 8); } }
#pragma unroll
          for (int u = 0; u < 4; ++u) if (dst[u]) { float f[8]; unpack8(v[u], f); *(f32x4*)dst[u] = (f32x4){f[0], f[1], f[2], f[3]}; *(f32x4*)(dst[u] + 4) = (f32x4){f[4], f[5], f[6], f[7]}; } } }
    { constexpr int N0 = 3 * DEC_BATCH * 512, N1 = N0 + BATCH * 15 * 512, N2 = N1 + DEC_BATCH * 15 * 512, N3 = N2 + BATCH * 2 * 512, N4 = N3 + DEC_BATCH * 2 * 512;
      static_assert(N4 <= 256 * NTHREADS, "one element per thread");
      int i = gtid; float val = 0.f; float* dst = nullptr;
      if (i < N0) { const int g = i / (DEC_BATCH * 512), ii = i % (DEC_BATCH * 512), hd = ii & 255, kv = (ii >> 8) & 1, b = ii >> 9;
          val = bf2f(Y[(size_t)(MP + b) * N_IN + (kv ? OFF_V : OFF_K) + g * 256 + hd]); dst = out + (g == 0 ? O_KVS0 : (g == 1 ? O_KVS1 : O_KVS2)) + (size_t)layer * DEC_BATCH * 512 + ii; }
      else if (i < N1) { i -= N0; const int cc = i & 511, j = (i >> 9) % 15, b = (i >> 9) / 15;
          val = bf2f(Y[(size_t)(b * SEQ + SEQ - 15 + j) * N_IN + OFF_P + cc]); dst = out + O_POOLP + (size_t)layer * BATCH * 15 * 512 + i; }
      else if (i < N2) { i -= N1; const int cc = i & 511, j = (i >> 9) % 15, b = (i >> 9) / 15;
          val = (j < 14) ? p.state_pool()[((size_t)(layer * DEC_BATCH + b) * 15 + j + 1) * 512 + cc] : bf2f(Y[(size_t)(MP + b) * N_IN + OFF_P + cc]); dst = out + O_POOLS + (size_t)layer * DEC_BATCH * 15 * 512 + i; }
      else if (i < N3) { i -= N2; const int cc = i & 511, j = (i >> 9) & 1, b = i >> 10; const bf16* yr = Y + (size_t)(b * SEQ + SEQ - 2 + j) * N_IN;
          val = bf2f(yr[OFF_GC + cc]) * bf2f(yr[OFF_HC + cc]); dst = out + O_CONVP + (size_t)layer * BATCH * 2 * 512 + i; }
      else if (i < N4) { i -= N3; const int cc = i & 511, j = (i >> 9) & 1, b = i >> 10; const bf16* yr = Y + (size_t)(MP + b) * N_IN;
          val = (j == 0) ? p.state_conv()[((size_t)(layer * DEC_BATCH + b) * 2 + 1) * 512 + cc] : bf2f(yr[OFF_GC + cc]) * bf2f(yr[OFF_HC + cc]); dst = out + O_CONVS + (size_t)layer * DEC_BATCH * 2 * 512 + i; }
      if (dst) *dst = val; }
    constexpr int NB0 = 32;
    if (c.bid < NB0) return;
    const int mb = c.bid - NB0, mG = c.G - NB0, mgw = mb * NWAVES + c.wave, mNGW = mG * NWAVES;
    for (int row = mgw; row < MT; row += mNGW) poolconv_row(p, Y, A2, layer, row, c.lane);
    if (c.wave == 0 && mb < DEC_BATCH * 12) { const int it = mb; attn_sample_item(p, Y, biasT, (bf16*)(ws + WS_OG), (float*)(ws + WS_LSE), layer, it / 12, (it / 3) % 4, it % 3, ps, c.lane); }
    __syncthreads();
    attn_block_items(Y, biasT, (bf16*)(ws + WS_OG), (float*)(ws + WS_LSE), mb, mG, BATCH * 3 * 4 * 32, c.lds, c.tid);
}

__device__ __forceinline__ void ffnact_phase(const PL p, const Ctx& c, int layer, unsigned char* ws, float* outp) {
    const bf16* UP = (const bf16*)(ws + WS_Y); bf16* ACT = (bf16*)(ws + WS_ACT);
    const float* fw = p.ffn_conv_w() + (size_t)layer * 3 * N_UP;
    const int gtid = c.gw * 64 + c.lane, gsz = c.NGW * 64;
    constexpr int CH = D_FF / 8;
    for (int idx = gtid; idx < (MP / 32 + DEC_BATCH) * CH; idx += gsz) {
        const int ri = idx / CH, j0 = (idx % CH) * 8, row = ri < MP / 32 ? (ri >> 1) * 64 + (ri & 1) : MP + (ri - MP / 32);
        const bf16* r0 = UP + (size_t)row * N_UP;
        float a[8], b[8], ga[8], va[8];
        unpack8(*(const v4u*)(r0 + j0), ga); unpack8(*(const v4u*)(r0 + D_FF + j0), va);
#pragma unroll
        for (int j = 0; j < 8; ++j) { a[j] = ga[j] * fw[2 * N_UP + j0 + j]; b[j] = va[j] * fw[2 * N_UP + D_FF + j0 + j]; }
        if (row < MP) { const int t = row % SEQ;
            if (t >= 1) { unpack8(*(const v4u*)(r0 - N_UP + j0), ga); unpack8(*(const v4u*)(r0 - N_UP + D_FF + j0), va);
#pragma unroll
                for (int j = 0; j < 8; ++j) { a[j] = fmaf(ga[j], fw[N_UP + j0 + j], a[j]); b[j] = fmaf(va[j], fw[N_UP + D_FF + j0 + j], b[j]); } }
            if (t >= 2) { unpack8(*(const v4u*)(r0 - 2 * N_UP + j0), ga); unpack8(*(const v4u*)(r0 - 2 * N_UP + D_FF + j0), va);
#pragma unroll
                for (int j = 0; j < 8; ++j) { a[j] = fmaf(ga[j], fw[j0 + j], a[j]); b[j] = fmaf(va[j], fw[D_FF + j0 + j], b[j]); } }
        } else { const float* st = p.state_ffn() + (size_t)(layer * DEC_BATCH + (row - MP)) * 2 * N_UP;
#pragma unroll
            for (int j = 0; j < 8; ++j) { a[j] = fmaf(st[N_UP + j0 + j], fw[N_UP + j0 + j], a[j]); b[j] = fmaf(st[N_UP + D_FF + j0 + j], fw[N_UP + D_FF + j0 + j], b[j]);
                                          a[j] = fmaf(st[j0 + j], fw[j0 + j], a[j]); b[j] = fmaf(st[D_FF + j0 + j], fw[D_FF + j0 + j], b[j]); } }
        float o[8];
#pragma unroll
        for (int j = 0; j < 8; ++j) o[j] = gelu_tanh(a[j]) * b[j];
        *(v4u*)(ACT + (size_t)row * D_FF + j0) = pack8(o);
    }
    float* out = outp;
    for (int i = gtid; i < BATCH * 2 * N_UP; i += gsz) { const int cc = i % N_UP, j = (i / N_UP) & 1, b = i / (2 * N_UP);
        out[O_FFNP + (size_t)layer * BATCH * 2 * N_UP + i] = bf2f(UP[(size_t)(b * SEQ + SEQ - 2 + j) * N_UP + cc]); }
    for (int i = gtid; i < DEC_BATCH * 2 * N_UP; i += gsz) { const int cc = i % N_UP, j = (i / N_UP) & 1, b = i / (2 * N_UP);
        out[O_FFNS + (size_t)layer * DEC_BATCH * 2 * N_UP + i] = (j == 0) ? p.state_ffn()[((size_t)(layer * DEC_BATCH + b) * 2 + 1) * N_UP + cc] : bf2f(UP[(size_t)(MP + b) * N_UP + cc]); }
}


#define XB_TMO      128
#define XB_XCNT(j)  (256  + 64 * (j))
#define XB_XSUB(j)  (1280 + 64 * (j))
#define XB_XGEN(j)  (2304 + 64 * (j))
#define XB_TOP      3328
#define XB_TOPGEN   3392
#define XCD_BAR_WORDS 3456
#define XB_SPIN_CAP (1u << 22)
__device__ __forceinline__ unsigned xb_ld(unsigned* p)              { return __hip_atomic_load(p, __ATOMIC_RELAXED, __HIP_MEMORY_SCOPE_AGENT); }
__device__ __forceinline__ unsigned xb_add(unsigned* p, unsigned v) { return __hip_atomic_fetch_add(p, v, __ATOMIC_RELAXED, __HIP_MEMORY_SCOPE_AGENT); }
__device__ __forceinline__ unsigned xb_xcc_id() { return (unsigned)__builtin_amdgcn_s_getreg((3 << 11) | 20) & 0xFu; }
#define XB_SPIN(cond, bar) do { unsigned _sp = 0; while (cond) { __builtin_amdgcn_s_sleep(1); \
    if ((++_sp & 255u) == 0u) { if (xb_ld(&(bar)[XB_TMO])) break; if (_sp > XB_SPIN_CAP) { atomicAdd(&(bar)[XB_TMO], 1u); break; } } } } while (0)
__device__ __forceinline__ void xcd_barrier_complete(unsigned* bar, unsigned x, unsigned G, unsigned& nloc, unsigned& nx) {
    unsigned sum, cnt, mine, sp = 0u;
    for (;;) {
        sum = 0u; cnt = 0u; mine = 0u;
#pragma unroll
        for (unsigned j = 0; j < 16; ++j) { const unsigned c = xb_ld(&bar[XB_XCNT(j)]); sum += c; cnt += (c > 0u) ? 1u : 0u; mine = (j == x) ? c : mine; }
        if (sum == G) break;
        __builtin_amdgcn_s_sleep(1);
        if ((++sp & 255u) == 0u) { if (xb_ld(&bar[XB_TMO])) break; if (sp > XB_SPIN_CAP) { atomicAdd(&bar[XB_TMO], 1u); break; } }
    }
    nloc = mine > 0u ? mine : 1u; nx = cnt > 0u ? cnt : 1u;
}
__device__ __forceinline__ void xcd_barrier(unsigned* bar, volatile LAS unsigned* st, unsigned G) {
    asm volatile("s_waitcnt vmcnt(0)" ::: "memory");
    __syncthreads();
    if (threadIdx.x == 0) {
        const unsigned x = xb_xcc_id();
        __builtin_amdgcn_s_waitcnt(0);
        unsigned nloc = st[0], nx = st[1];
        if (nloc == 0u) { xcd_barrier_complete(bar, x, G, nloc, nx); st[0] = nloc; st[1] = nx;
            bool even = (nx == 8u);
#pragma unroll
            for (unsigned j = 0; j < 8; ++j) even = even && (xb_ld(&bar[XB_XCNT(j)]) * 8u == G);
            st[4] = even ? 1u : 0u; }
        const unsigned old = xb_add(&bar[XB_XSUB(x)], 1u);
        const unsigned gen = old / nloc;
        if (old + 1u == (gen + 1u) * nloc) {
            __builtin_amdgcn_fence(__ATOMIC_RELEASE, "agent");
            asm volatile("s_waitcnt vmcnt(0)" ::: "memory");
            const unsigned og = xb_add(&bar[XB_TOP], 1u);
            const unsigned tg = og / nx;
            if (og + 1u == (tg + 1u) * nx) xb_add(&bar[XB_TOPGEN], 1u);
            else XB_SPIN(xb_ld(&bar[XB_TOPGEN]) == tg, bar);
            __builtin_amdgcn_fence(__ATOMIC_ACQUIRE, "agent");
            xb_add(&bar[XB_XGEN(x)], 1u);
            asm volatile("s_waitcnt vmcnt(0)" ::: "memory");
        } else {
            XB_SPIN(xb_ld(&bar[XB_XGEN(x)]) == gen, bar);
            __builtin_amdgcn_fence(__ATOMIC_ACQUIRE, "agent");
            asm volatile("s_waitcnt vmcnt(0)" ::: "memory");
        }
    }
    __syncthreads();
}

constexpr int PPL = 10;
constexpr int N_PHASES = 3 + DEPTH * PPL;
__global__ void __launch_bounds__(NTHREADS, 2) mk_fwd(Params prm) {
    extern __shared__ __attribute__((aligned(16))) unsigned char lds_raw[];
    { const unsigned* src = (const unsigned*)&prm; LAS unsigned* dst = (LAS unsigned*)((LAS unsigned char*)lds_raw + PARAM_LDS_OFF);
      for (int i = threadIdx.x; i < (int)(sizeof(Params) / 4); i += NTHREADS) dst[i] = src[i]; }
    volatile LAS unsigned* bar_st = (volatile LAS unsigned*)((LAS unsigned char*)lds_raw + 131072 + 512);
    if (threadIdx.x == 0) { bar_st[0] = 0u; bar_st[1] = 0u; bar_st[2] = 0u; bar_st[3] = 0u; bar_st[4] = 0u; }
    __syncthreads();
    const int ph_lo = prm.ph_lo, ph_hi = prm.ph_hi + prm.rc, rp = prm.rp, rc = prm.rc;
    if (ph_hi - ph_lo > 1 && threadIdx.x == 0) { const unsigned x = xb_xcc_id(); bar_st[2] = xb_add((unsigned*)(prm.ws + WS_CTL) + XB_XCNT(x), 1u); bar_st[3] = x; }
    for (int it = ph_lo; it < ph_hi; ++it) {
        const int ph = (it <= rp) ? it : (it <= rp + rc ? rp : it - rc);
        int tid_ = threadIdx.x, bid_ = blockIdx.x, G_ = gridDim.x;
        int lz_ = 0; asm volatile("" : "+s"(lz_));
        volatile LAS unsigned* bst = bar_st + lz_;
        if (bst[4] != 0u) bid_ = (int)(bst[2] * 8u + bst[3]);
        bid_ = __builtin_amdgcn_readfirstlane(bid_);
        PL p; p.b = (LAS const unsigned char*)lds_raw + PARAM_LDS_OFF + lz_; asm volatile("" ::: "memory");

        unsigned char* ws = (unsigned char*)p.ldp((int)offsetof(Params, ws)); float* outp = (float*)p.ldp((int)offsetof(Params, out));
        asm volatile("" : "+v"(tid_)); asm volatile("" : "+s"(bid_)); asm volatile("" : "+s"(G_));
        Ctx c;
        c.lds = (LAS unsigned char*)lds_raw; c.tid = tid_; c.lane = tid_ & 63; c.wave = __builtin_amdgcn_readfirstlane(tid_ >> 6);
        c.bid = bid_; c.G = G_; c.gw = bid_ * NWAVES + c.wave; c.NGW = G_ * NWAVES;
        const int G = G_;
        bf16* H = (bf16*)(ws + WS_H); bf16* Y = (bf16*)(ws + WS_Y); bf16* A2 = (bf16*)(ws + WS_A2); bf16* T = (bf16*)(ws + WS_T);
        bf16* MG = (bf16*)(ws + WS_MG); bf16* ACT = (bf16*)(ws + WS_ACT); float* XS = (float*)(ws + WS_XS); bf16* XB = (bf16*)(ws + WS_XB);
        const float* modb = (const float*)(ws + WS_MOD);
        float* yp = outp + O_YP; float* ys = outp + O_YS;
        if (ph == 0) phase_A(p, c, ws);
        else if (ph == 1) modsum_phase(p, c, ws);
        else if (ph == 2) rownorm_phase(c, p.x_prompt(), nullptr, p.x_sample(), nullptr, nullptr, nullptr, 0, nullptr, nullptr, nullptr, p.norm_g(), modb, 0, 1, H);
        else {
            const int l = (ph - 3) / PPL, spx = (ph - 3) % PPL, sp = spx <= 1 ? spx : spx - 1;
            const float* mod = modb + (size_t)l * NB * N_MOD * D_MODEL;
            const float* ng = p.norm_g() + (size_t)l * 4 * D_MODEL;
            const bf16* WTin = (const bf16*)(ws + WS_WTIN + l * SZ_WTIN); const bf16* WTbr = (const bf16*)(ws + WS_WTBR + l * SZ_WTBR);
            const bf16* WTo = (const bf16*)(ws + WS_WTO + l * SZ_WTO); const bf16* WTup = (const bf16*)(ws + WS_WTUP + l * SZ_WTUP); const bf16* WTdn = (const bf16*)(ws + WS_WTDN + l * SZ_WTDN);
            pg8::StaticOrder S;
            if (spx == 2) {
                attn_combine_phase(c, (const bf16*)(ws + WS_OG), (const float*)(ws + WS_LSE), A2);
            } else if (sp == 0) {
                pg8::Gemm g{H, WTin, MP, N_IN - 256, D_MODEL, D_MODEL, D_MODEL}; S.init(g, G, c.bid);
                pg8::EpiBf16 E{Y, N_IN, c.lds};
                pg8::gemm_phase<pg8::EpiBf16, true>(c.lds, c.tid, g, S, E);
                gemv8(c, c.gw, c.NGW, H + (size_t)MP * D_MODEL, D_MODEL, D_MODEL, WTin, D_MODEL, N_IN, StBf16{Y + (size_t)MP * N_IN, N_IN});
            } else if (sp == 1) {
                { pg8::Gemm g{H, WTin + (size_t)(N_IN - 256) * D_MODEL, MP, 256, D_MODEL, D_MODEL, D_MODEL}; S.init(g, G, c.bid);
                  pg8::EpiBf16 E{Y + (N_IN - 256), N_IN, c.lds};
                  pg8::gemm_phase<pg8::EpiBf16, true>(c.lds, c.tid, g, S, E); }
                mixer_phase(p, c, l, ws, outp);
            } else if (sp == 2) {
                { pg8::Gemm g{A2, WTbr, MP, D_MODEL, K_BR, K_BR, K_BR}; pg8::SegOrder S3; S3.init(g, c.bid);
                  pg8::EpiGate E{Y + OFF_GL, N_IN, MG};
                  pg8::gemm_phase<pg8::EpiGate, true>(c.lds, c.tid, g, S3, E); }
                gemv8_branch(c, A2 + (size_t)MP * K_BR, WTbr, Y + (size_t)MP * N_IN, MG + (size_t)MP * D_MODEL);
            } else if (sp == 3) {
                pg8::Gemm g{MG, WTo, MP, D_MODEL, D_MODEL, D_MODEL, D_MODEL}; S.init(g, G, c.bid);
                pg8::EpiBf16 E{T, D_MODEL, c.lds};
                pg8::gemm_phase<pg8::EpiBf16, false>(c.lds, c.tid, g, S, E);
                gemv8(c, c.gw, c.NGW, MG + (size_t)MP * D_MODEL, D_MODEL, D_MODEL, WTo, D_MODEL, D_MODEL, StBf16{T + (size_t)MP * D_MODEL, D_MODEL});
            } else if (sp == 4) {
                rownorm_phase(c, p.x_prompt(), l == 0 ? (const bf16*)nullptr : XB, l == 0 ? p.x_sample() : ys, T, ng + D_MODEL, mod, 2, nullptr, XB, XS, ng + 2 * D_MODEL, mod, 3, 4, H);
            } else if (sp == 5) {
                pg8::Gemm g{H, WTup, MP, N_UP, D_MODEL, D_MODEL, D_MODEL}; S.init(g, G, c.bid);
                EpiFfn E{ACT, Y, p.ffn_conv_w() + (size_t)l * 3 * N_UP};
                pg8::gemm_phase<EpiFfn, true>(c.lds, c.tid, g, S, E);
                if (c.bid >= 128) gemv8(c, (c.bid - 128) * NWAVES + c.wave, (c.G - 128) * NWAVES, H + (size_t)MP * D_MODEL, D_MODEL, D_MODEL, WTup, D_MODEL, N_UP, StBf16Up{Y + (size_t)MP * N_UP});
            } else if (sp == 6) {
                ffnact_phase(p, c, l, ws, outp);
            } else if (sp == 7) {
                pg8::Gemm g{ACT, WTdn, MP, D_MODEL, D_FF, D_FF, D_FF}; S.init(g, G, c.bid);
                pg8::EpiBf16 E{T, D_MODEL, c.lds};
                pg8::gemm_phase<pg8::EpiBf16, false>(c.lds, c.tid, g, S, E);
                gemv8(c, c.gw, c.NGW, ACT + (size_t)MP * D_FF, D_FF, D_FF, WTdn, D_FF, D_MODEL, StBf16{T + (size_t)MP * D_MODEL, D_MODEL});
            } else {
                const bool lastl = (l == DEPTH - 1);
                rownorm_phase(c, nullptr, XB, XS, T, ng + 3 * D_MODEL, mod, 5, yp, lastl ? (bf16*)nullptr : XB, ys, lastl ? nullptr : p.norm_g() + (size_t)(l + 1) * 4 * D_MODEL, modb + (size_t)(l + 1) * NB * N_MOD * D_MODEL, 0, 1, H);
            }
        }
        if (it + 1 < ph_hi) xcd_barrier((unsigned*)(ws + WS_CTL), bst, (unsigned)G_);
    }
}

extern "C" void kernel_launch(void* const* d_in, const int* in_sizes, int n_in, void* d_out, int out_size, void* d_ws, size_t ws_size, hipStream_t stream) {
    static int grid = 0;
    if (grid == 0) {
        if (n_in != 25 || (size_t)out_size != O_END || ws_size < WS_END) { fprintf(stderr, "kernel_launch: unexpected sizes n_in %d out %d (want %zu) ws %zu (want %zu)\n", n_in, out_size, (size_t)O_END, ws_size, (size_t)WS_END); grid = -1; return; }
        int dev = 0, cus = 0, per_cu = 0;
        hipGetDevice(&dev); hipDeviceGetAttribute(&cus, hipDeviceAttributeMultiprocessorCount, dev);
        if (hipFuncSetAttribute((const void*)mk_fwd, hipFuncAttributeMaxDynamicSharedMemorySize, LDS_BYTES) != hipSuccess) { fprintf(stderr, "kernel_launch: hipFuncSetAttribute failed\n"); grid = -1; return; }
        hipOccupancyMaxActiveBlocksPerMultiprocessor(&per_cu, (const void*)mk_fwd, NTHREADS, LDS_BYTES);
        if (per_cu < 1) { fprintf(stderr, "kernel_launch: occupancy query says %d blocks per CU\n", per_cu); grid = -1; return; }
        grid = cus;
    }
    if (grid < 0) return;
    (void)hipMemsetAsync((char*)d_ws + WS_CTL, 0, 16384, stream);
    Params p{};
    const float** pp = &p.x_prompt;
    for (int i = 0; i < 25; ++i) pp[i] = (const float*)d_in[i];
    p.out = (float*)d_out; p.ws = (unsigned char*)d_ws;
    for (int g = 0; g < 3; ++g) { const int dil = (g == 0) ? 1 : (g == 1 ? 4 : 16);
        for (int n = 0; n <= 128; ++n) { const int dist = n * dil; int bucket;
            if (dist < 16) bucket = dist; else { const int large = 16 + (int)(std::log((double)dist / 16.0) / std::log(2048.0 / 16.0) * 16.0); bucket = large < 31 ? large : 31; }
            p.tab.b[g][n] = (unsigned char)bucket; } }
#if MK_PER_PHASE
    for (int ph = 0; ph < N_PHASES; ++ph) { p.ph_lo = ph; p.ph_hi = ph + 1; hipLaunchKernelGGL(mk_fwd, dim3(grid), dim3(NTHREADS), LDS_BYTES, stream, p); }
#else
    p.ph_lo = 0; p.ph_hi = N_PHASES; p.rp = PROBE_RP; p.rc = PROBE_RC;
    void* args[] = {&p};
    hipError_t e = hipLaunchCooperativeKernel((const void*)mk_fwd, dim3(grid), dim3(NTHREADS), args, LDS_BYTES, stream);
    if (e != hipSuccess) fprintf(stderr, "kernel_launch: cooperative launch failed: %s\n", hipGetErrorString(e));
#endif
}
```

Measured before the change: 2.385 ms.

## Rebalance sample GEMV work, batch pooling rows, and transpose gate epilogue via LDS

Several changes land together in the persistent megakernel. The sample-group GEMVs now run before the prompt GEMM tiles on half of the blocks to balance load. Pooling/conv rows are processed in groups of five with a sliding-window sum instead of re-summing up to 15 rows each. The gate epilogue transposes loads and stores through LDS so global accesses are row-contiguous, and the FFN activation vectorises conv weight loads. The cross-XCD barrier also swaps acquire fences for buffer_inv, and the state-copy loop moves to a subset of blocks. The mix of scheduling, memory-access and barrier changes risks load imbalance and subtle cache-coherence issues.

```diff
diff --git a/kernel.hip b/kernel.hip
--- a/kernel.hip
+++ b/kernel.hip
@@ -62,8 +62,8 @@
     __device__ __forceinline__ void operator()(const f32x4 (&acc)[2][2][4][2], const Unit& u, int wr, int wc, int fr, int fq) const {
         LAS unsigned char* sc = lds + EPI_LDS_OFF + (wr * 4 + wc) * 1280;
         const int lane = fq * 16 + fr, lr = lane >> 2, ls = lane & 3;
-        LAS u32x4* wp = (LAS u32x4*)(sc + fr * 80 + fq * 16);
-        const LAS u32x4* rp = (const LAS u32x4*)(sc + lr * 80 + ls * 16);
+        volatile LAS u32x4* wp = (volatile LAS u32x4*)(sc + fr * 80 + fq * 16);
+        const volatile LAS u32x4* rp = (const volatile LAS u32x4*)(sc + lr * 80 + ls * 16);
         const int row0 = u.pm * BM + wr * 64 + lr, col0 = u.pn * BM + wc * 32 + 8 * ls;
 #pragma unroll
         for (int ai = 0; ai < 2; ++ai)
@@ -93,9 +93,13 @@
 };
 struct EpiGate {
     static constexpr bool PERM = true, KEEP_ACC = true;
-    const bf16_t* gl0; int ldg; bf16_t* MG;
+    const bf16_t* gl0; int ldg; bf16_t* MG; LAS unsigned char* lds;
     __device__ __forceinline__ void operator()(f32x4 (&acc)[2][2][4][2], const Unit& u, int wr, int wc, int fr, int fq) const {
-        const int row0 = u.pm * BM + wr * 64 + fr, col0 = u.pn * BM + wc * 32 + 8 * fq, seg = u.seg;
+        const int seg = u.seg, lane = fq * 16 + fr, lr = lane >> 2, ls = lane & 3;
+        LAS unsigned char* sc = lds + EPI_LDS_OFF + (wr * 4 + wc) * 1280;
+        volatile LAS u32x4* pm_ = (volatile LAS u32x4*)(sc + lr * 80 + ls * 16);
+        volatile LAS u32x4* pa_ = (volatile LAS u32x4*)(sc + fr * 80 + fq * 16);
+        const int rowL = u.pm * BM + wr * 64 + lr, colL = u.pn * BM + wc * 32 + 8 * ls;
         const bf16_t* gn = gl0 + 2048 * seg;
         const bf16_t* gd = gl0 + 2048 * (seg < 2 ? seg + 1 : seg);
 #pragma unroll
@@ -104,13 +108,14 @@
 #pragma unroll
             for (int m = 0; m < 4; ++m)
 #pragma unroll
-                for (int bj = 0; bj < 2; ++bj) { const size_t o = (size_t)(row0 + ai * HALF + m * 16) * ldg + col0 + bj * HALF;
+                for (int bj = 0; bj < 2; ++bj) { const size_t o = (size_t)(rowL + ai * HALF + m * 16) * ldg + colL + bj * HALF;
                     gw[m][bj] = *(const u32x4*)(gn + o); hw[m][bj] = *(const u32x4*)(gd + o); }
 #pragma unroll
             for (int m = 0; m < 4; ++m)
 #pragma unroll
-                for (int bj = 0; bj < 2; ++bj) { const int r = row0 + ai * HALF + m * 16, c = col0 + bj * HALF;
-                    const u32x4 g4 = gw[m][bj], h4 = hw[m][bj];
+                for (int bj = 0; bj < 2; ++bj) {
+                    *pm_ = gw[m][bj]; const u32x4 g4 = *pa_;
+                    *pm_ = hw[m][bj]; const u32x4 h4 = *pa_;
                     float g[8], h[8];
                     g[0] = bf_lo(g4.x); g[1] = bf_hi(g4.x); g[2] = bf_lo(g4.y); g[3] = bf_hi(g4.y); g[4] = bf_lo(g4.z); g[5] = bf_hi(g4.z); g[6] = bf_lo(g4.w); g[7] = bf_hi(g4.w);
                     h[0] = bf_lo(h4.x); h[1] = bf_hi(h4.x); h[2] = bf_lo(h4.y); h[3] = bf_hi(h4.y); h[4] = bf_lo(h4.z); h[5] = bf_hi(h4.z); h[6] = bf_lo(h4.w); h[7] = bf_hi(h4.w);
@@ -119,7 +124,8 @@
                     for (int j = 0; j < 8; ++j) { const float num = (seg < 2) ? (1.0f + __expf(-h[j])) : 1.0f;
                         v[j] = acc[ai][bj][m][j >> 2][j & 3] * num * __builtin_amdgcn_rcpf(1.0f + __expf(-g[j])); acc[ai][bj][m][j >> 2][j & 3] = v[j]; }
                     if (seg == 2) { u32x4 w; w.x = cvt_pk_bf16(v[0], v[1]); w.y = cvt_pk_bf16(v[2], v[3]); w.z = cvt_pk_bf16(v[4], v[5]); w.w = cvt_pk_bf16(v[6], v[7]);
-                        *(u32x4*)(MG + (size_t)r * 2048 + c) = w; } }
+                        *pa_ = w; const u32x4 t = *pm_;
+                        *(u32x4*)(MG + (size_t)(rowL + ai * HALF + m * 16) * 2048 + colL + bj * HALF) = t; } }
         }
     }
 };
@@ -760,50 +766,145 @@
 }
 __device__ __forceinline__ void poolconv_row(const PL p, const bf16* Y, bf16* A2, int layer, int row, int lane) {
     const bf16* yr = Y + (size_t)row * N_IN;
-    const int c0 = lane * 8, w = 2 << (lane >> 4);
-    float cur[8], s[8];
-    unpack8(*(const v4u*)(yr + OFF_P + c0), cur);
-#pragma unroll
-    for (int j = 0; j < 8; ++j) s[j] = cur[j];
-    float inv;
-    if (row < MP) { const int t = row % SEQ, cnt = (t + 1 < w) ? (t + 1) : w;
-        for (int i = 1; i < cnt; ++i) { float f[8]; unpack8(*(const v4u*)(yr - (size_t)i * N_IN + OFF_P + c0), f);
+    const int c0 = lane * 8, grp = lane >> 4, w = 2 << grp;
+    const v4u curw = *(const v4u*)(yr + OFF_P + c0);
+    const v4u gbw = *(const v4u*)(yr + OFF_GB + c0), gcw = *(const v4u*)(yr + OFF_GC + c0), hcw = *(const v4u*)(yr + OFF_HC + c0);
+    const float* cw = p.conv_w() + (size_t)layer * 3 * 512 + c0;
+    f32x4 cwv[3][2];
+#pragma unroll
+    for (int t = 0; t < 3; ++t) { cwv[t][0] = *(const f32x4*)(cw + t * 512); cwv[t][1] = *(const f32x4*)(cw + t * 512 + 4); }
+    float s[8], cur[8], u1[8], u2[8], inv;
+    if (row < MP) {
+        const int t = row % SEQ, cnt = (t + 1 < w) ? (t + 1) : w;
+        v4u ld[15];
+#pragma unroll
+        for (int i = 1; i < 16; ++i) { ld[i - 1] = (v4u){0u, 0u, 0u, 0u}; if (i < cnt) ld[i - 1] = *(const v4u*)(yr - (size_t)i * N_IN + OFF_P + c0); }
+        const bf16* y1 = yr - (t >= 1 ? N_IN : 0); const bf16* y2 = yr - (t >= 2 ? 2 * N_IN : 0);
+        const v4u g1 = *(const v4u*)(y1 + OFF_GC + c0), h1 = *(const v4u*)(y1 + OFF_HC + c0), g2 = *(const v4u*)(y2 + OFF_GC + c0), h2 = *(const v4u*)(y2 + OFF_HC + c0);
+        const float k1 = t >= 1 ? 1.f : 0.f, k2 = t >= 2 ? 1.f : 0.f;
+        unpack8(curw, cur);
+#pragma unroll
+        for (int j = 0; j < 8; ++j) s[j] = cur[j];
+#pragma unroll
+        for (int i = 1; i < 16; ++i) { float f[8]; unpack8(ld[i - 1], f);
 #pragma unroll
             for (int j = 0; j < 8; ++j) s[j] += f[j]; }
         inv = 1.0f / (float)cnt;
-    } else { const float* st = p.state_pool() + (size_t)(layer * DEC_BATCH + (row - MP)) * 15 * 512 + c0;
+        float a[8], b[8];
+        unpack8(g1, a); unpack8(h1, b);
+#pragma unroll
+        for (int j = 0; j < 8; ++j) u1[j] = a[j] * b[j] * k1;
+        unpack8(g2, a); unpack8(h2, b);
+#pragma unroll
+        for (int j = 0; j < 8; ++j) u2[j] = a[j] * b[j] * k2;
+    } else {
+        unpack8(curw, cur);
+#pragma unroll
+        for (int j = 0; j < 8; ++j) s[j] = cur[j];
+        const float* st = p.state_pool() + (size_t)(layer * DEC_BATCH + (row - MP)) * 15 * 512 + c0;
         for (int i = 1; i < w; ++i) { const f32x4 a = *(const f32x4*)(st + (size_t)(15 - i) * 512), b = *(const f32x4*)(st + (size_t)(15 - i) * 512 + 4);
             s[0] += a.x; s[1] += a.y; s[2] += a.z; s[3] += a.w; s[4] += b.x; s[5] += b.y; s[6] += b.z; s[7] += b.w; }
-        inv = 1.0f / (float)w; }
-    float pm[8];
+        inv = 1.0f / (float)w;
+        const float* sc = p.state_conv() + (size_t)(layer * DEC_BATCH + (row - MP)) * 2 * 512 + c0;
+#pragma unroll
+        for (int j = 0; j < 8; ++j) { u2[j] = sc[j]; u1[j] = sc[512 + j]; }
+    }
+    float pm[8], gb[8], gc[8], hc[8], cb[8];
 #pragma unroll
     for (int j = 0; j < 8; ++j) pm[j] = s[j] * inv - cur[j];
-    float gb[8], gc[8], hc[8], u0[8], u1[8], u2[8];
-    unpack8(*(const v4u*)(yr + OFF_GB + c0), gb); unpack8(*(const v4u*)(yr + OFF_GC + c0), gc); unpack8(*(const v4u*)(yr + OFF_HC + c0), hc);
-#pragma unroll
-    for (int j = 0; j < 8; ++j) { u0[j] = gc[j] * hc[j]; u1[j] = 0.f; u2[j] = 0.f; }
-    if (row < MP) { const int t = row % SEQ;
-        if (t >= 1) { unpack8(*(const v4u*)(yr - N_IN + OFF_GC + c0), gc); unpack8(*(const v4u*)(yr - N_IN + OFF_HC + c0), hc);
-#pragma unroll
-            for (int j = 0; j < 8; ++j) u1[j] = gc[j] * hc[j]; }
-        if (t >= 2) { unpack8(*(const v4u*)(yr - 2 * N_IN + OFF_GC + c0), gc); unpack8(*(const v4u*)(yr - 2 * N_IN + OFF_HC + c0), hc);
-#pragma unroll
-            for (int j = 0; j < 8; ++j) u2[j] = gc[j] * hc[j]; }
-    } else { const float* st = p.state_conv() + (size_t)(layer * DEC_BATCH + (row - MP)) * 2 * 512 + c0;
-#pragma unroll
-        for (int j = 0; j < 8; ++j) { u2[j] = st[j]; u1[j] = st[512 + j]; } }
-    const float* cw = p.conv_w() + (size_t)layer * 3 * 512 + c0;
-    float cb[8];
-#pragma unroll
-    for (int j = 0; j < 8; ++j) cb[j] = gb[j] * (u2[j] * cw[j] + u1[j] * cw[512 + j] + u0[j] * cw[1024 + j]);
+    unpack8(gbw, gb); unpack8(gcw, gc); unpack8(hcw, hc);
+#pragma unroll
+    for (int j = 0; j < 8; ++j) { const float u0 = gc[j] * hc[j]; cb[j] = gb[j] * (u2[j] * cwv[0][j >> 2][j & 3] + u1[j] * cwv[1][j >> 2][j & 3] + u0 * cwv[2][j >> 2][j & 3]); }
     *(v4u*)(A2 + (size_t)row * K_BR + c0) = pack8(pm);
     *(v4u*)(A2 + (size_t)row * K_BR + 512 + c0) = pack8(cb);
 }
+__device__ __forceinline__ void poolconv_rows5(const PL p, const bf16* Y, bf16* A2, int layer, int r0, int nr, int lane) {
+    const int c0 = lane * 8, grp = lane >> 4, w = 2 << grp;
+    const float* cw = p.conv_w() + (size_t)layer * 3 * 512 + c0;
+    f32x4 cwv[3][2];
+#pragma unroll
+    for (int t = 0; t < 3; ++t) { cwv[t][0] = *(const f32x4*)(cw + t * 512); cwv[t][1] = *(const f32x4*)(cw + t * 512 + 4); }
+    v4u P[20], GC[7], HC[7], GB[5];
+#pragma unroll
+    for (int m = 0; m < 20; ++m) P[m] = (v4u){0u, 0u, 0u, 0u};
+    const bf16* yb = Y + OFF_P + c0;
+    if (grp == 3) {
+#pragma unroll
+        for (int m = 0; m < 8; ++m) { const int rr = r0 - 15 + m; P[m] = *(const v4u*)(yb + (size_t)(rr < 0 ? 0 : rr) * N_IN); } }
+    if (grp >= 2) {
+#pragma unroll
+        for (int m = 8; m < 12; ++m) { const int rr = r0 - 15 + m; P[m] = *(const v4u*)(yb + (size_t)(rr < 0 ? 0 : rr) * N_IN); } }
+    if (grp >= 1) {
+#pragma unroll
+        for (int m = 12; m < 14; ++m) { const int rr = r0 - 15 + m; P[m] = *(const v4u*)(yb + (size_t)(rr < 0 ? 0 : rr) * N_IN); } }
+#pragma unroll
+    for (int m = 14; m < 20; ++m) { const int rr = r0 - 15 + m; P[m] = *(const v4u*)(yb + (size_t)(rr < 0 ? 0 : rr) * N_IN); }
+#pragma unroll
+    for (int m = 0; m < 7; ++m) { const int rr = r0 - 2 + m; const bf16* yr = Y + (size_t)(rr < 0 ? 0 : rr) * N_IN + c0; GC[m] = *(const v4u*)(yr + OFF_GC); HC[m] = *(const v4u*)(yr + OFF_HC); }
+#pragma unroll
+    for (int q = 0; q < 5; ++q) GB[q] = *(const v4u*)(Y + (size_t)(r0 + q) * N_IN + OFF_GB + c0);
+    v4u pmw[5];
+    float s[8];
+#pragma unroll
+    for (int q = 0; q < 5; ++q) {
+        const int t = (r0 + q) % SEQ, cnt = (t + 1 < w) ? (t + 1) : w;
+        float cur[8]; unpack8(P[15 + q], cur);
+        if (q == 0) {
+#pragma unroll
+            for (int j = 0; j < 8; ++j) s[j] = cur[j];
+#pragma unroll
+            for (int i = 1; i < 16; ++i) { float f[8]; unpack8(P[15 - i], f); const bool in = i < cnt;
+#pragma unroll
+                for (int j = 0; j < 8; ++j) s[j] += in ? f[j] : 0.f; }
+        } else {
+            const bool fresh = (t == 0), drop = (t >= w);
+            float old[8];
+#pragma unroll
+            for (int j = 0; j < 8; ++j) old[j] = 0.f;
+            { float f2[8], f4[8], f8[8], f16[8]; unpack8(P[13 + q], f2); unpack8(P[11 + q], f4); unpack8(P[7 + q], f8); unpack8(P[q - 1], f16);
+#pragma unroll
+              for (int j = 0; j < 8; ++j) old[j] = grp == 0 ? f2[j] : (grp == 1 ? f4[j] : (grp == 2 ? f8[j] : f16[j])); }
+#pragma unroll
+            for (int j = 0; j < 8; ++j) s[j] = fresh ? cur[j] : (s[j] + cur[j] - (drop ? old[j] : 0.f));
+        }
+        const float inv = 1.0f / (float)cnt;
+        float pm[8];
+#pragma unroll
+        for (int j = 0; j < 8; ++j) pm[j] = s[j] * inv - cur[j];
+        pmw[q] = pack8(pm);
+    }
+    v4u cbw[5];
+    { float ua[8], ub[8], uc[8];
+      { float a[8], b[8]; unpack8(GC[0], a); unpack8(HC[0], b);
+#pragma unroll
+        for (int j = 0; j < 8; ++j) ua[j] = a[j] * b[j];
+        unpack8(GC[1], a); unpack8(HC[1], b);
+#pragma unroll
+        for (int j = 0; j < 8; ++j) ub[j] = a[j] * b[j]; }
+#pragma unroll
+      for (int q = 0; q < 5; ++q) {
+          const int t = (r0 + q) % SEQ;
+          float a[8], b[8], gb[8], cb[8]; unpack8(GC[q + 2], a); unpack8(HC[q + 2], b); unpack8(GB[q], gb);
+          const float k1 = t >= 1 ? 1.f : 0.f, k2 = t >= 2 ? 1.f : 0.f;
+#pragma unroll
+          for (int j = 0; j < 8; ++j) { uc[j] = a[j] * b[j];
+              cb[j] = gb[j] * ((ua[j] * k2) * cwv[0][j >> 2][j & 3] + (ub[j] * k1) * cwv[1][j >> 2][j & 3] + uc[j] * cwv[2][j >> 2][j & 3]); }
+          cbw[q] = pack8(cb);
+#pragma unroll
+          for (int j = 0; j < 8; ++j) { ua[j] = ub[j]; ub[j] = uc[j]; }
+      } }
+#pragma unroll
+    for (int q = 0; q < 5; ++q) if (q < nr) { *(v4u*)(A2 + (size_t)(r0 + q) * K_BR + c0) = pmw[q]; *(v4u*)(A2 + (size_t)(r0 + q) * K_BR + 512 + c0) = cbw[q]; }
+}
+
 __device__ __forceinline__ void mixer_phase(const PL p, const Ctx& c, int layer, unsigned char* ws, float* outp) {
     const bf16* Y = (const bf16*)(ws + WS_Y); bf16* A2 = (bf16*)(ws + WS_A2); const float* biasT = (const float*)(ws + WS_BIAS);
     LAS float* ps = (LAS float*)(c.lds + c.wave * 1024);
     float* out = outp;
-    const int gtid = c.gw * 64 + c.lane, gsz = c.NGW * 64;
+    constexpr int NB0 = 32;
+    if (c.bid < NB0) return;
+    const int mb = c.bid - NB0, mG = c.G - NB0, mgw = mb * NWAVES + c.wave, mNGW = mG * NWAVES;
+    const int gtid = mgw * 64 + c.lane, gsz = mNGW * 64;
     { constexpr int NQ = BATCH * (128 + 512 + 2048) * 64;
       for (int q0 = gtid; q0 < NQ; q0 += 4 * gsz) {
           v4u v[4]; float* dst[4];
@@ -815,8 +916,8 @@
 #pragma unroll
           for (int u = 0; u < 4; ++u) if (dst[u]) { float f[8]; unpack8(v[u], f); *(f32x4*)dst[u] = (f32x4){f[0], f[1], f[2], f[3]}; *(f32x4*)(dst[u] + 4) = (f32x4){f[4], f[5], f[6], f[7]}; } } }
     { constexpr int N0 = 3 * DEC_BATCH * 512, N1 = N0 + BATCH * 15 * 512, N2 = N1 + DEC_BATCH * 15 * 512, N3 = N2 + BATCH * 2 * 512, N4 = N3 + DEC_BATCH * 2 * 512;
-      static_assert(N4 <= 256 * NTHREADS, "one element per thread");
-      int i = gtid; float val = 0.f; float* dst = nullptr;
+      for (int i0 = gtid; i0 < N4; i0 += gsz) {
+      int i = i0; float val = 0.f; float* dst = nullptr;
       if (i < N0) { const int g = i / (DEC_BATCH * 512), ii = i % (DEC_BATCH * 512), hd = ii & 255, kv = (ii >> 8) & 1, b = ii >> 9;
           val = bf2f(Y[(size_t)(MP + b) * N_IN + (kv ? OFF_V : OFF_K) + g * 256 + hd]); dst = out + (g == 0 ? O_KVS0 : (g == 1 ? O_KVS1 : O_KVS2)) + (size_t)layer * DEC_BATCH * 512 + ii; }
       else if (i < N1) { i -= N0; const int cc = i & 511, j = (i >> 9) % 15, b = (i >> 9) / 15;
@@ -827,12 +928,14 @@
           val = bf2f(yr[OFF_GC + cc]) * bf2f(yr[OFF_HC + cc]); dst = out + O_CONVP + (size_t)layer * BATCH * 2 * 512 + i; }
       else if (i < N4) { i -= N3; const int cc = i & 511, j = (i >> 9) & 1, b = i >> 10; const bf16* yr = Y + (size_t)(MP + b) * N_IN;
           val = (j == 0) ? p.state_conv()[((size_t)(layer * DEC_BATCH + b) * 2 + 1) * 512 + cc] : bf2f(yr[OFF_GC + cc]) * bf2f(yr[OFF_HC + cc]); dst = out + O_CONVS + (size_t)layer * DEC_BATCH * 2 * 512 + i; }
-      if (dst) *dst = val; }
-    constexpr int NB0 = 32;
-    if (c.bid < NB0) return;
-    const int mb = c.bid - NB0, mG = c.G - NB0, mgw = mb * NWAVES + c.wave, mNGW = mG * NWAVES;
-    for (int row = mgw; row < MT; row += mNGW) poolconv_row(p, Y, A2, layer, row, c.lane);
-    if (c.wave == 0 && mb < DEC_BATCH * 12) { const int it = mb; attn_sample_item(p, Y, biasT, (bf16*)(ws + WS_OG), (float*)(ws + WS_LSE), layer, it / 12, (it / 3) % 4, it % 3, ps, c.lane); }
+      if (dst) *dst = val; } }
+    if (mG == 224) {
+        poolconv_rows5(p, Y, A2, layer, mgw < 768 ? 4 * mgw : 3072 + 5 * (mgw - 768), mgw < 768 ? 4 : 5, c.lane);
+        if (mgw < DEC_BATCH) poolconv_row(p, Y, A2, layer, MP + mgw, c.lane);
+    } else {
+        for (int row = mgw; row < MT; row += mNGW) poolconv_row(p, Y, A2, layer, row, c.lane);
+    }
+    if (c.wave == 0 && mb >= 96 && mb < 96 + DEC_BATCH * 12) { const int it = mb - 96; attn_sample_item(p, Y, biasT, (bf16*)(ws + WS_OG), (float*)(ws + WS_LSE), layer, it / 12, (it / 3) % 4, it % 3, ps, c.lane); }
     __syncthreads();
     attn_block_items(Y, biasT, (bf16*)(ws + WS_OG), (float*)(ws + WS_LSE), mb, mG, BATCH * 3 * 4 * 32, c.lds, c.tid);
 }
@@ -844,25 +947,34 @@
     constexpr int CH = D_FF / 8;
     for (int idx = gtid; idx < (MP / 32 + DEC_BATCH) * CH; idx += gsz) {
         const int ri = idx / CH, j0 = (idx % CH) * 8, row = ri < MP / 32 ? (ri >> 1) * 64 + (ri & 1) : MP + (ri - MP / 32);
-        const bf16* r0 = UP + (size_t)row * N_UP;
-        float a[8], b[8], ga[8], va[8];
-        unpack8(*(const v4u*)(r0 + j0), ga); unpack8(*(const v4u*)(r0 + D_FF + j0), va);
-#pragma unroll
-        for (int j = 0; j < 8; ++j) { a[j] = ga[j] * fw[2 * N_UP + j0 + j]; b[j] = va[j] * fw[2 * N_UP + D_FF + j0 + j]; }
+        const bf16* r0 = UP + (size_t)row * N_UP + j0;
+        const float* fwj = fw + j0;
+        f32x4 wg[3][2], wv[3][2];
+#pragma unroll
+        for (int t = 0; t < 3; ++t)
+#pragma unroll
+            for (int h = 0; h < 2; ++h) { wg[t][h] = *(const f32x4*)(fwj + (size_t)t * N_UP + 4 * h); wv[t][h] = *(const f32x4*)(fwj + (size_t)t * N_UP + D_FF + 4 * h); }
+        float g0[8], v0[8], g1[8], v1[8], g2[8], v2[8];
+        unpack8(*(const v4u*)r0, g0); unpack8(*(const v4u*)(r0 + D_FF), v0);
         if (row < MP) { const int t = row % SEQ;
-            if (t >= 1) { unpack8(*(const v4u*)(r0 - N_UP + j0), ga); unpack8(*(const v4u*)(r0 - N_UP + D_FF + j0), va);
-#pragma unroll
-                for (int j = 0; j < 8; ++j) { a[j] = fmaf(ga[j], fw[N_UP + j0 + j], a[j]); b[j] = fmaf(va[j], fw[N_UP + D_FF + j0 + j], b[j]); } }
-            if (t >= 2) { unpack8(*(const v4u*)(r0 - 2 * N_UP + j0), ga); unpack8(*(const v4u*)(r0 - 2 * N_UP + D_FF + j0), va);
-#pragma unroll
-                for (int j = 0; j < 8; ++j) { a[j] = fmaf(ga[j], fw[j0 + j], a[j]); b[j] = fmaf(va[j], fw[D_FF + j0 + j], b[j]); } }
-        } else { const float* st = p.state_ffn() + (size_t)(layer * DEC_BATCH + (row - MP)) * 2 * N_UP;
-#pragma unroll
-            for (int j = 0; j < 8; ++j) { a[j] = fmaf(st[N_UP + j0 + j], fw[N_UP + j0 + j], a[j]); b[j] = fmaf(st[N_UP + D_FF + j0 + j], fw[N_UP + D_FF + j0 + j], b[j]);
-                                          a[j] = fmaf(st[j0 + j], fw[j0 + j], a[j]); b[j] = fmaf(st[D_FF + j0 + j], fw[D_FF + j0 + j], b[j]); } }
+            const bf16* r1 = r0 - (t >= 1 ? N_UP : 0); const bf16* r2 = r0 - (t >= 2 ? 2 * N_UP : 0);
+            const v4u a1 = *(const v4u*)r1, b1 = *(const v4u*)(r1 + D_FF), a2 = *(const v4u*)r2, b2 = *(const v4u*)(r2 + D_FF);
+            const float k1 = t >= 1 ? 1.f : 0.f, k2 = t >= 2 ? 1.f : 0.f;
+            unpack8(a1, g1); unpack8(b1, v1); unpack8(a2, g2); unpack8(b2, v2);
+#pragma unroll
+            for (int j = 0; j < 8; ++j) { g1[j] *= k1; v1[j] *= k1; g2[j] *= k2; v2[j] *= k2; }
+        } else { const float* st = p.state_ffn() + (size_t)(layer * DEC_BATCH + (row - MP)) * 2 * N_UP + j0;
+#pragma unroll
+            for (int h = 0; h < 2; ++h) { const f32x4 x1 = *(const f32x4*)(st + N_UP + 4 * h), y1 = *(const f32x4*)(st + N_UP + D_FF + 4 * h), x2 = *(const f32x4*)(st + 4 * h), y2 = *(const f32x4*)(st + D_FF + 4 * h);
+#pragma unroll
+                for (int e = 0; e < 4; ++e) { g1[4 * h + e] = x1[e]; v1[4 * h + e] = y1[e]; g2[4 * h + e] = x2[e]; v2[4 * h + e] = y2[e]; } }
+        }
         float o[8];
 #pragma unroll
-        for (int j = 0; j < 8; ++j) o[j] = gelu_tanh(a[j]) * b[j];
+        for (int j = 0; j < 8; ++j) { const int h = j >> 2, e = j & 3;
+            const float a = fmaf(g2[j], wg[0][h][e], fmaf(g1[j], wg[1][h][e], g0[j] * wg[2][h][e]));
+            const float b = fmaf(v2[j], wv[0][h][e], fmaf(v1[j], wv[1][h][e], v0[j] * wv[2][h][e]));
+            o[j] = gelu_tanh(a) * b; }
         *(v4u*)(ACT + (size_t)row * D_FF + j0) = pack8(o);
     }
     float* out = outp;
@@ -914,17 +1026,17 @@
         const unsigned gen = old / nloc;
         if (old + 1u == (gen + 1u) * nloc) {
             __builtin_amdgcn_fence(__ATOMIC_RELEASE, "agent");
+            asm volatile("buffer_inv sc1" ::: "memory");
             asm volatile("s_waitcnt vmcnt(0)" ::: "memory");
             const unsigned og = xb_add(&bar[XB_TOP], 1u);
             const unsigned tg = og / nx;
             if (og + 1u == (tg + 1u) * nx) xb_add(&bar[XB_TOPGEN], 1u);
             else XB_SPIN(xb_ld(&bar[XB_TOPGEN]) == tg, bar);
-            __builtin_amdgcn_fence(__ATOMIC_ACQUIRE, "agent");
             xb_add(&bar[XB_XGEN(x)], 1u);
             asm volatile("s_waitcnt vmcnt(0)" ::: "memory");
         } else {
+            asm volatile("buffer_inv sc1" ::: "memory");
             XB_SPIN(xb_ld(&bar[XB_XGEN(x)]) == gen, bar);
-            __builtin_amdgcn_fence(__ATOMIC_ACQUIRE, "agent");
             asm volatile("s_waitcnt vmcnt(0)" ::: "memory");
         }
     }
@@ -976,37 +1088,45 @@
             } else if (sp == 0) {
                 pg8::Gemm g{H, WTin, MP, N_IN - 256, D_MODEL, D_MODEL, D_MODEL}; S.init(g, G, c.bid);
                 pg8::EpiBf16 E{Y, N_IN, c.lds};
+                const int nb = ((0x5320 >> (4 * ((c.bid >> 3) & 3))) & 15) * c.NGW;
+                gemv8(c, c.gw, c.NGW, H + (size_t)MP * D_MODEL, D_MODEL, D_MODEL, WTin, D_MODEL, nb < N_IN ? nb : N_IN, StBf16{Y + (size_t)MP * N_IN, N_IN});
                 pg8::gemm_phase<pg8::EpiBf16, true>(c.lds, c.tid, g, S, E);
-                gemv8(c, c.gw, c.NGW, H + (size_t)MP * D_MODEL, D_MODEL, D_MODEL, WTin, D_MODEL, N_IN, StBf16{Y + (size_t)MP * N_IN, N_IN});
+                gemv8(c, c.gw + nb, c.NGW, H + (size_t)MP * D_MODEL, D_MODEL, D_MODEL, WTin, D_MODEL, N_IN, StBf16{Y + (size_t)MP * N_IN, N_IN});
             } else if (sp == 1) {
                 { pg8::Gemm g{H, WTin + (size_t)(N_IN - 256) * D_MODEL, MP, 256, D_MODEL, D_MODEL, D_MODEL}; S.init(g, G, c.bid);
                   pg8::EpiBf16 E{Y + (N_IN - 256), N_IN, c.lds};
                   pg8::gemm_phase<pg8::EpiBf16, true>(c.lds, c.tid, g, S, E); }
                 mixer_phase(p, c, l, ws, outp);
             } else if (sp == 2) {
+                const bool early = ((c.bid >> 3) & 1) != 0;
+                if (early) gemv8_branch(c, A2 + (size_t)MP * K_BR, WTbr, Y + (size_t)MP * N_IN, MG + (size_t)MP * D_MODEL);
                 { pg8::Gemm g{A2, WTbr, MP, D_MODEL, K_BR, K_BR, K_BR}; pg8::SegOrder S3; S3.init(g, c.bid);
-                  pg8::EpiGate E{Y + OFF_GL, N_IN, MG};
+                  pg8::EpiGate E{Y + OFF_GL, N_IN, MG, c.lds};
                   pg8::gemm_phase<pg8::EpiGate, true>(c.lds, c.tid, g, S3, E); }
-                gemv8_branch(c, A2 + (size_t)MP * K_BR, WTbr, Y + (size_t)MP * N_IN, MG + (size_t)MP * D_MODEL);
+                if (!early) gemv8_branch(c, A2 + (size_t)MP * K_BR, WTbr, Y + (size_t)MP * N_IN, MG + (size_t)MP * D_MODEL);
             } else if (sp == 3) {
                 pg8::Gemm g{MG, WTo, MP, D_MODEL, D_MODEL, D_MODEL, D_MODEL}; S.init(g, G, c.bid);
                 pg8::EpiBf16 E{T, D_MODEL, c.lds};
+                const bool early = ((c.bid >> 3) & 1) != 0;
+                if (early) gemv8(c, c.gw, c.NGW, MG + (size_t)MP * D_MODEL, D_MODEL, D_MODEL, WTo, D_MODEL, D_MODEL, StBf16{T + (size_t)MP * D_MODEL, D_MODEL});
                 pg8::gemm_phase<pg8::EpiBf16, false>(c.lds, c.tid, g, S, E);
-                gemv8(c, c.gw, c.NGW, MG + (size_t)MP * D_MODEL, D_MODEL, D_MODEL, WTo, D_MODEL, D_MODEL, StBf16{T + (size_t)MP * D_MODEL, D_MODEL});
+                if (!early) gemv8(c, c.gw, c.NGW, MG + (size_t)MP * D_MODEL, D_MODEL, D_MODEL, WTo, D_MODEL, D_MODEL, StBf16{T + (size_t)MP * D_MODEL, D_MODEL});
             } else if (sp == 4) {
                 rownorm_phase(c, p.x_prompt(), l == 0 ? (const bf16*)nullptr : XB, l == 0 ? p.x_sample() : ys, T, ng + D_MODEL, mod, 2, nullptr, XB, XS, ng + 2 * D_MODEL, mod, 3, 4, H);
             } else if (sp == 5) {
                 pg8::Gemm g{H, WTup, MP, N_UP, D_MODEL, D_MODEL, D_MODEL}; S.init(g, G, c.bid);
                 EpiFfn E{ACT, Y, p.ffn_conv_w() + (size_t)l * 3 * N_UP};
+                if (c.bid >= 128) gemv8(c, (c.bid - 128) * NWAVES + c.wave, (c.G - 128) * NWAVES, H + (size_t)MP * D_MODEL, D_MODEL, D_MODEL, WTup, D_MODEL, N_UP, StBf16Up{Y + (size_t)MP * N_UP});
                 pg8::gemm_phase<EpiFfn, true>(c.lds, c.tid, g, S, E);
-                if (c.bid >= 128) gemv8(c, (c.bid - 128) * NWAVES + c.wave, (c.G - 128) * NWAVES, H + (size_t)MP * D_MODEL, D_MODEL, D_MODEL, WTup, D_MODEL, N_UP, StBf16Up{Y + (size_t)MP * N_UP});
             } else if (sp == 6) {
                 ffnact_phase(p, c, l, ws, outp);
             } else if (sp == 7) {
                 pg8::Gemm g{ACT, WTdn, MP, D_MODEL, D_FF, D_FF, D_FF}; S.init(g, G, c.bid);
                 pg8::EpiBf16 E{T, D_MODEL, c.lds};
+                const bool early = ((c.bid >> 3) & 1) != 0;
+                if (early) gemv8(c, c.gw, c.NGW, ACT + (size_t)MP * D_FF, D_FF, D_FF, WTdn, D_FF, D_MODEL, StBf16{T + (size_t)MP * D_MODEL, D_MODEL});
                 pg8::gemm_phase<pg8::EpiBf16, false>(c.lds, c.tid, g, S, E);
-                gemv8(c, c.gw, c.NGW, ACT + (size_t)MP * D_FF, D_FF, D_FF, WTdn, D_FF, D_MODEL, StBf16{T + (size_t)MP * D_MODEL, D_MODEL});
+                if (!early) gemv8(c, c.gw, c.NGW, ACT + (size_t)MP * D_FF, D_FF, D_FF, WTdn, D_FF, D_MODEL, StBf16{T + (size_t)MP * D_MODEL, D_MODEL});
             } else {
                 const bool lastl = (l == DEPTH - 1);
                 rownorm_phase(c, nullptr, XB, XS, T, ng + 3 * D_MODEL, mod, 5, yp, lastl ? (bf16*)nullptr : XB, ys, lastl ? nullptr : p.norm_g() + (size_t)(l + 1) * 4 * D_MODEL, modb + (size_t)(l + 1) * NB * N_MOD * D_MODEL, 0, 1, H);
```

Measured after the change: 2.326 ms, median of 3. 1.03x faster.
